# Performance work log

Hardware: AMD Instinct MI355X
Metric: run time of the kernel (lower is better)

Reference implementation:

```python
"""One inference step of a 2-layer hybrid decoder (gated DeltaNet / DSA sparse attention, interleaved),
serving a prompt group and a sample group with the same weights.

Trunk: 16 learned meta tokens are prepended to each prompt sequence. Layer i uses mixer (i mod 2):
  even layers: gated DeltaNet (combined in-projection -> short causal depthwise conv on q/k/v ->
               per-head decay gated delta rule, chunked with per-token causality -> gated RMSNorm -> out-proj)
  odd layers : DSA sparse attention (combined in-projection -> partial rotary -> lightning indexer
               I[t,s] = sum_h w[t,h] relu(q_idx[t,h].k_idx[s]) -> per-query top-k -> gathered GQA softmax)
Each mixer and each squared-ReLU MLP is wrapped in DeepNorm post-LN: x <- LN(alpha*x + f(x)).

Inputs:
  x_prompt (BATCH, SEQ, D_MODEL); x_sample (DEC_BATCH, DEC_SEQ, D_MODEL)
  state_gdn (N_GDN_LAYERS, DEC_BATCH, GDN_V_HEADS, GDN_HEAD_K, GDN_HEAD_V)   recurrent delta-rule matrix
  state_gdn_conv (N_GDN_LAYERS, DEC_BATCH, GDN_CONV_WIDTH-1, GDN_CONV_DIM) last pre-conv q/k/v rows
  cache_k, cache_v (N_DSA_LAYERS, N_POOL, PAGE_SIZE, ATT_KV_HEADS, ATT_HEAD_DIM) paged K/V (rotary applied)
  cache_idx_k (N_DSA_LAYERS, N_POOL, PAGE_SIZE, IDX_HEAD_DIM) paged indexer keys
  page_table (DEC_BATCH, PAST_LEN // PAGE_SIZE) int32 logical -> physical page
  then weights.
Output tuple:
  y_prompt (BATCH, SEQ, D_MODEL), y_sample (DEC_BATCH, DEC_SEQ, D_MODEL),
  gdn_state_prompt (N_GDN_LAYERS, BATCH, GDN_V_HEADS, GDN_HEAD_K, GDN_HEAD_V),
  gdn_conv_prompt (N_GDN_LAYERS, BATCH, GDN_CONV_WIDTH-1, GDN_CONV_DIM),
  gdn_state_sample (N_GDN_LAYERS, DEC_BATCH, GDN_V_HEADS, GDN_HEAD_K, GDN_HEAD_V),
  gdn_conv_sample (N_GDN_LAYERS, DEC_BATCH, GDN_CONV_WIDTH-1, GDN_CONV_DIM),
  k_prompt, v_prompt (N_DSA_LAYERS, BATCH, SEQ+N_META, ATT_KV_HEADS, ATT_HEAD_DIM),
  idx_k_prompt (N_DSA_LAYERS, BATCH, SEQ+N_META, IDX_HEAD_DIM),
  k_sample, v_sample (N_DSA_LAYERS, DEC_BATCH, DEC_SEQ, ATT_KV_HEADS, ATT_HEAD_DIM),
  idx_k_sample (N_DSA_LAYERS, DEC_BATCH, DEC_SEQ, IDX_HEAD_DIM)
"""
import math
import jax, jax.numpy as jnp
from jax import lax
import numpy as np

D_MODEL = 1024
BATCH = 4
SEQ = 4096
DEPTH = 2
DEC_BATCH = 128
DEC_SEQ = 4
PAST_LEN = 2048
PAGE_SIZE = 128

N_META = 16
D_FF = 4 * D_MODEL
LN_EPS = 1e-5
DEEPNORM_ALPHA = (2 * DEPTH) ** 0.25
DEEPNORM_BETA = (8 * DEPTH) ** -0.25
N_GDN_LAYERS = (DEPTH + 1) // 2
N_DSA_LAYERS = DEPTH // 2

GDN_K_HEADS = 8
GDN_V_HEADS = 16
GDN_HEAD_K = 128
GDN_HEAD_V = 128
GDN_KEY_DIM = GDN_K_HEADS * GDN_HEAD_K
GDN_VALUE_DIM = GDN_V_HEADS * GDN_HEAD_V
GDN_CONV_DIM = 2 * GDN_KEY_DIM + GDN_VALUE_DIM
GDN_CONV_WIDTH = 4
GDN_CHUNK = 64
GDN_IN_DIM = GDN_CONV_DIM + GDN_VALUE_DIM + 2 * GDN_V_HEADS
L2_EPS = 1e-6
RMS_EPS = 1e-6

ATT_HEADS = 8
ATT_KV_HEADS = 2
ATT_HEAD_DIM = 128
IDX_HEADS = 8
IDX_HEAD_DIM = 64
TOPK_MAX = 256
Q_BLOCK = 128
ROPE_THETA = 500000.0
ATT_ROT_DIM = ATT_HEAD_DIM // 4
IDX_ROT_DIM = IDX_HEAD_DIM // 4
DSA_SIZES = (ATT_HEADS * ATT_HEAD_DIM, ATT_KV_HEADS * ATT_HEAD_DIM, ATT_KV_HEADS * ATT_HEAD_DIM,
             IDX_HEADS * IDX_HEAD_DIM, IDX_HEAD_DIM, IDX_HEADS)
DSA_IN_DIM = sum(DSA_SIZES)


F32 = jnp.float32


def _layernorm(x, g, b):
    xf = x.astype(F32)
    mu = jnp.mean(xf, -1, keepdims=True)
    var = jnp.mean(jnp.square(xf - mu), -1, keepdims=True)
    return ((xf - mu) * lax.rsqrt(var + LN_EPS) * g.astype(F32) + b.astype(F32)).astype(x.dtype)


def _l2norm(x):
    xf = x.astype(F32)
    return xf * lax.rsqrt(jnp.sum(xf * xf, -1, keepdims=True) + L2_EPS)


def _rope_partial(x, pos, rot_dim):
    half = rot_dim // 2
    inv_freq = ROPE_THETA ** (-jnp.arange(half, dtype=F32) * 2.0 / rot_dim)
    ang = pos.astype(F32)[:, None] * inv_freq[None, :]
    cos = jnp.cos(ang)[:, None, :]
    sin = jnp.sin(ang)[:, None, :]
    xf = x.astype(F32)
    x1 = xf[..., :half]
    x2 = xf[..., half:rot_dim]
    out = jnp.concatenate([x1 * cos - x2 * sin, x2 * cos + x1 * sin, xf[..., rot_dim:]], -1)
    return out.astype(x.dtype)


def _sqrelu_mlp(x, w1, w2):
    return jnp.square(jax.nn.relu(x @ w1)) @ w2


def _gdn_project(x, w_in):
    proj = x @ w_in
    c0 = GDN_CONV_DIM
    c1 = c0 + GDN_VALUE_DIM
    mixed = proj[..., :c0]
    z = proj[..., c0:c1]
    b = proj[..., c1:c1 + GDN_V_HEADS]
    a = proj[..., c1 + GDN_V_HEADS:]
    return mixed, z, b, a


def _causal_conv_silu(xp, conv_w, T):
    out = xp[:, 0:T] * conv_w[0]
    for j in range(1, GDN_CONV_WIDTH):
        out = out + xp[:, j:j + T] * conv_w[j]
    return jax.nn.silu(out)


def _gdn_heads(mixed_c, b, a, a_log, dt_bias):
    B, T, _ = mixed_c.shape
    rep = GDN_V_HEADS // GDN_K_HEADS
    q = mixed_c[..., :GDN_KEY_DIM].reshape(B, T, GDN_K_HEADS, GDN_HEAD_K)
    k = mixed_c[..., GDN_KEY_DIM:2 * GDN_KEY_DIM].reshape(B, T, GDN_K_HEADS, GDN_HEAD_K)
    v = mixed_c[..., 2 * GDN_KEY_DIM:].reshape(B, T, GDN_V_HEADS, GDN_HEAD_V).astype(F32)
    q = jnp.repeat(_l2norm(q), rep, axis=2) * (GDN_HEAD_K ** -0.5)
    k = jnp.repeat(_l2norm(k), rep, axis=2)
    beta = jax.nn.sigmoid(b.astype(F32))
    g = -jnp.exp(a_log.astype(F32)) * jax.nn.softplus(a.astype(F32) + dt_bias.astype(F32))
    return q, k, v, beta, g


def _gdn_chunked(q, k, v, beta, g, s0):
    B, T, H, _ = q.shape
    dv = v.shape[-1]
    C = GDN_CHUNK
    N = T // C

    def to_chunks(t):
        return jnp.moveaxis(t.reshape((B, N, C) + t.shape[2:]), 3, 1)

    qc, kc, vc, bc = to_chunks(q), to_chunks(k), to_chunks(v), to_chunks(beta)
    gc = jnp.cumsum(to_chunks(g), axis=-1)
    tril = jnp.tril(jnp.ones((C, C), bool))
    strict = jnp.tril(jnp.ones((C, C), bool), -1)
    diff = gc[..., :, None] - gc[..., None, :]
    decay = jnp.where(tril, jnp.exp(jnp.where(tril, diff, 0.0)), 0.0)
    kk = jnp.einsum('bhncd,bhnsd->bhncs', kc, kc)
    a_mat = jnp.where(strict, kk * decay * bc[..., :, None], 0.0)
    eye = jnp.eye(C, dtype=F32)
    rhs = jnp.concatenate([vc * bc[..., None], kc * (bc * jnp.exp(gc))[..., None]], -1)
    sol = lax.linalg.triangular_solve(eye + a_mat, rhs, left_side=True, lower=True,
                                      unit_diagonal=True)
    u = sol[..., :dv]
    w = sol[..., dv:]
    qk = jnp.einsum('bhncd,bhnsd->bhncs', qc, kc) * decay
    qg = qc * jnp.exp(gc)[..., None]
    glast = gc[..., -1]
    kd = kc * jnp.exp(glast[..., None] - gc)[..., None]

    def step(S, xs):
        u_i, w_i, qg_i, qk_i, kd_i, gl_i = xs
        v_new = u_i - jnp.einsum('bhck,bhkv->bhcv', w_i, S)
        o = jnp.einsum('bhck,bhkv->bhcv', qg_i, S) + jnp.einsum('bhcs,bhsv->bhcv', qk_i, v_new)
        S = S * jnp.exp(gl_i)[..., None, None] + jnp.einsum('bhck,bhcv->bhkv', kd_i, v_new)
        return S, o

    xs = tuple(jnp.moveaxis(t, 2, 0) for t in (u, w, qg, qk, kd, glast))
    s_final, o = lax.scan(step, s0, xs)
    o = jnp.moveaxis(o, 0, 2).reshape(B, H, T, dv).transpose(0, 2, 1, 3)
    return o, s_final


def _gdn_output(o, z, norm_w, w_out, dtype):
    B, T = o.shape[:2]
    on = o * lax.rsqrt(jnp.mean(o * o, -1, keepdims=True) + RMS_EPS) * norm_w.astype(F32)
    zf = z.astype(F32).reshape(B, T, GDN_V_HEADS, GDN_HEAD_V)
    out = (on * jax.nn.silu(zf)).reshape(B, T, GDN_VALUE_DIM).astype(dtype)
    return out @ w_out


def _gdn_prompt(x, w_in, conv_w, a_log, dt_bias, norm_w, w_out):
    B, L, _ = x.shape
    mixed, z, b, a = _gdn_project(x, w_in)
    xp = jnp.concatenate([jnp.zeros((B, GDN_CONV_WIDTH - 1, GDN_CONV_DIM), mixed.dtype), mixed], 1)
    conv_tail = xp[:, -(GDN_CONV_WIDTH - 1):]
    q, k, v, beta, g = _gdn_heads(_causal_conv_silu(xp, conv_w, L), b, a, a_log, dt_bias)
    n_pad = (-N_META) % GDN_CHUNK
    n_tail = (-(n_pad + L)) % GDN_CHUNK

    def padt(t):
        return jnp.pad(t, ((0, 0), (n_pad, n_tail)) + ((0, 0),) * (t.ndim - 2))

    s0 = jnp.zeros((B, GDN_V_HEADS, GDN_HEAD_K, GDN_HEAD_V), F32)
    o, s_final = _gdn_chunked(padt(q), padt(k), padt(v), padt(beta), padt(g), s0)
    o = o[:, n_pad:n_pad + L]
    return _gdn_output(o, z, norm_w, w_out, x.dtype), s_final, conv_tail


def _gdn_sample(x, state, conv_state, w_in, conv_w, a_log, dt_bias, norm_w, w_out):
    B, T, _ = x.shape
    mixed, z, b, a = _gdn_project(x, w_in)
    xp = jnp.concatenate([conv_state.astype(mixed.dtype), mixed], 1)
    conv_new = xp[:, -(GDN_CONV_WIDTH - 1):]
    q, k, v, beta, g = _gdn_heads(_causal_conv_silu(xp, conv_w, T), b, a, a_log, dt_bias)

    def step(S, xs):
        q_t, k_t, v_t, b_t, g_t = xs
        S = S * jnp.exp(g_t)[..., None, None]
        delta = (v_t - jnp.einsum('bhk,bhkv->bhv', k_t, S)) * b_t[..., None]
        S = S + jnp.einsum('bhk,bhv->bhkv', k_t, delta)
        return S, jnp.einsum('bhk,bhkv->bhv', q_t, S)

    xs = tuple(jnp.moveaxis(t, 1, 0) for t in (q, k, v, beta, g))
    s_new, o = lax.scan(step, state.astype(F32), xs)
    o = jnp.moveaxis(o, 0, 1)
    return _gdn_output(o, z, norm_w, w_out, x.dtype), s_new, conv_new


def _dsa_project(x, pos, w_in, ik_g, ik_b):
    B, T, _ = x.shape
    splits = np.cumsum(DSA_SIZES)[:-1].tolist()
    q, k, v, iq, ik, iw = jnp.split(x @ w_in, splits, axis=-1)
    q = _rope_partial(q.reshape(B, T, ATT_HEADS, ATT_HEAD_DIM), pos, ATT_ROT_DIM)
    k = _rope_partial(k.reshape(B, T, ATT_KV_HEADS, ATT_HEAD_DIM), pos, ATT_ROT_DIM)
    v = v.reshape(B, T, ATT_KV_HEADS, ATT_HEAD_DIM)
    iq = _rope_partial(iq.reshape(B, T, IDX_HEADS, IDX_HEAD_DIM), pos, IDX_ROT_DIM)
    ik = _rope_partial(_layernorm(ik, ik_g, ik_b)[:, :, None, :], pos, IDX_ROT_DIM)[:, :, 0, :]
    iw = iw * (IDX_HEADS ** -0.5)
    return q, k, v, iq, ik, iw


def _index_topk(iq, iw, qpos, ik, topk):
    dots = jnp.einsum('bthd,bsd->bths', iq.astype(F32), ik.astype(F32))
    score = jnp.einsum('bth,bths->bts', iw.astype(F32), jax.nn.relu(dots)) * (IDX_HEAD_DIM ** -0.5)
    kpos = jnp.arange(ik.shape[1], dtype=jnp.int32)
    score = jnp.where(kpos[None, None, :] < N_META, jnp.inf, score)
    score = jnp.where(kpos[None, None, :] <= qpos[None, :, None], score, -jnp.inf)
    _, sel = lax.top_k(score, topk)
    valid = sel <= qpos[None, :, None]
    return sel, valid


def _sparse_attend(q, kg, vg, valid):
    B, T, H, Dh = q.shape
    G = H // ATT_KV_HEADS
    qg = q.reshape(B, T, ATT_KV_HEADS, G, Dh).astype(F32)
    s = jnp.einsum('bthgd,btkhd->bthgk', qg, kg.astype(F32)) * (Dh ** -0.5)
    s = jnp.where(valid[:, :, None, None, :], s, -jnp.inf)
    p = jax.nn.softmax(s, axis=-1)
    o = jnp.einsum('bthgk,btkhd->bthgd', p, vg.astype(F32))
    return o.reshape(B, T, H * Dh)


def _gather_rows(rows, sel):
    return jax.vmap(lambda r, s: r[s])(rows, sel)


def _dsa_prompt(x, w_in, ik_g, ik_b, w_o):
    B, L, _ = x.shape
    pos = jnp.arange(L, dtype=jnp.int32)
    q, k, v, iq, ik, iw = _dsa_project(x, pos, w_in, ik_g, ik_b)
    topk = min(TOPK_MAX, (L - N_META) // 4)
    n_blk = -(-L // Q_BLOCK)
    pad = n_blk * Q_BLOCK - L

    def padq(t):
        return jnp.pad(t, ((0, 0), (0, pad)) + ((0, 0),) * (t.ndim - 2))

    qp, iqp, iwp = padq(q), padq(iq), padq(iw)

    def block(i):
        s0 = i * Q_BLOCK
        qb = lax.dynamic_slice_in_dim(qp, s0, Q_BLOCK, axis=1)
        iqb = lax.dynamic_slice_in_dim(iqp, s0, Q_BLOCK, axis=1)
        iwb = lax.dynamic_slice_in_dim(iwp, s0, Q_BLOCK, axis=1)
        qpos = s0 + jnp.arange(Q_BLOCK, dtype=jnp.int32)
        sel, valid = _index_topk(iqb, iwb, qpos, ik, topk)
        return _sparse_attend(qb, _gather_rows(k, sel), _gather_rows(v, sel), valid)

    o = lax.map(block, jnp.arange(n_blk, dtype=jnp.int32))
    o = jnp.moveaxis(o, 0, 1).reshape(B, n_blk * Q_BLOCK, -1)[:, :L]
    return o.astype(x.dtype) @ w_o, k, v, ik


def _dsa_sample(x, cache_k, cache_v, cache_ik, page_table, w_in, ik_g, ik_b, w_o):
    B, T, _ = x.shape
    past = page_table.shape[1] * PAGE_SIZE
    pos = past + jnp.arange(T, dtype=jnp.int32)
    q, k, v, iq, ik, iw = _dsa_project(x, pos, w_in, ik_g, ik_b)
    ik_past = cache_ik[page_table].reshape(B, past, IDX_HEAD_DIM)
    ik_all = jnp.concatenate([ik_past.astype(ik.dtype), ik], 1)
    topk = min(TOPK_MAX, (past + T) // 4)
    sel, valid = _index_topk(iq, iw, pos, ik_all, topk)
    in_past = sel < past
    sp = jnp.minimum(sel, past - 1)
    phys = jax.vmap(lambda pt, s: pt[s])(page_table, sp // PAGE_SIZE)
    off = sp % PAGE_SIZE
    sn = jnp.clip(sel - past, 0, T - 1)

    def gather(pool, new):
        rows_past = pool[phys, off]
        rows_new = _gather_rows(new, sn)
        return jnp.where(in_past[..., None, None], rows_past.astype(new.dtype), rows_new)

    o = _sparse_attend(q, gather(cache_k, k), gather(cache_v, v), valid)
    return o.astype(x.dtype) @ w_o, k, v, ik


def setup_inputs(seed: int = 0) -> dict:
    key = jax.random.key(seed)
    ks = jax.random.split(key, 26)

    def nrm(kk, shape, scale=1.0):
        return jax.random.normal(kk, shape, F32) * scale

    n_pages = PAST_LEN // PAGE_SIZE
    n_used = DEC_BATCH * n_pages
    n_pool = n_used + (n_used + 3) // 4
    page_table = jax.random.permutation(ks[0], n_pool)[:n_used].reshape(DEC_BATCH, n_pages).astype(jnp.int32)
    ng, nd = N_GDN_LAYERS, N_DSA_LAYERS
    dt = jnp.exp(jax.random.uniform(ks[1], (ng, GDN_V_HEADS), F32, math.log(1e-3), math.log(1e-1)))
    return {
        "x_prompt": nrm(ks[2], (BATCH, SEQ, D_MODEL)),
        "x_sample": nrm(ks[3], (DEC_BATCH, DEC_SEQ, D_MODEL)),
        "state_gdn": nrm(ks[4], (ng, DEC_BATCH, GDN_V_HEADS, GDN_HEAD_K, GDN_HEAD_V), 0.2),
        "state_gdn_conv": nrm(ks[5], (ng, DEC_BATCH, GDN_CONV_WIDTH - 1, GDN_CONV_DIM)),
        "cache_k": nrm(ks[6], (nd, n_pool, PAGE_SIZE, ATT_KV_HEADS, ATT_HEAD_DIM)),
        "cache_v": nrm(ks[7], (nd, n_pool, PAGE_SIZE, ATT_KV_HEADS, ATT_HEAD_DIM)),
        "cache_idx_k": nrm(ks[8], (nd, n_pool, PAGE_SIZE, IDX_HEAD_DIM)),
        "page_table": page_table,
        "meta_tokens": nrm(ks[9], (N_META, D_MODEL)),
        "ln1_g": 1.0 + nrm(ks[10], (DEPTH, D_MODEL), 0.05),
        "ln1_b": nrm(ks[11], (DEPTH, D_MODEL), 0.02),
        "ln2_g": 1.0 + nrm(ks[12], (DEPTH, D_MODEL), 0.05),
        "ln2_b": nrm(ks[13], (DEPTH, D_MODEL), 0.02),
        "mlp_w1": nrm(ks[14], (DEPTH, D_MODEL, D_FF), D_MODEL ** -0.5),
        "mlp_w2": nrm(ks[15], (DEPTH, D_FF, D_MODEL), DEEPNORM_BETA * D_FF ** -0.5),
        "gdn_w_in": nrm(ks[16], (ng, D_MODEL, GDN_IN_DIM), D_MODEL ** -0.5),
        "gdn_conv_w": nrm(ks[17], (ng, GDN_CONV_WIDTH, GDN_CONV_DIM), GDN_CONV_WIDTH ** -0.5),
        "gdn_a_log": jnp.log(jax.random.uniform(ks[18], (ng, GDN_V_HEADS), F32, 1.0, 16.0)),
        "gdn_dt_bias": dt + jnp.log(-jnp.expm1(-dt)),
        "gdn_norm_w": 1.0 + nrm(ks[19], (ng, GDN_HEAD_V), 0.05),
        "gdn_w_out": nrm(ks[20], (ng, GDN_VALUE_DIM, D_MODEL), DEEPNORM_BETA * GDN_VALUE_DIM ** -0.5),
        "dsa_w_in": nrm(ks[21], (nd, D_MODEL, DSA_IN_DIM), D_MODEL ** -0.5),
        "dsa_ik_norm_g": 1.0 + nrm(ks[22], (nd, IDX_HEAD_DIM), 0.05),
        "dsa_ik_norm_b": nrm(ks[23], (nd, IDX_HEAD_DIM), 0.02),
        "dsa_w_o": nrm(ks[24], (nd, ATT_HEADS * ATT_HEAD_DIM, D_MODEL),
                       DEEPNORM_BETA * (ATT_HEADS * ATT_HEAD_DIM) ** -0.5),
    }


def reference(x_prompt, x_sample, state_gdn, state_gdn_conv, cache_k, cache_v, cache_idx_k, page_table,
              meta_tokens, ln1_g, ln1_b, ln2_g, ln2_b, mlp_w1, mlp_w2,
              gdn_w_in, gdn_conv_w, gdn_a_log, gdn_dt_bias, gdn_norm_w, gdn_w_out,
              dsa_w_in, dsa_ik_norm_g, dsa_ik_norm_b, dsa_w_o):
    B = x_prompt.shape[0]
    meta = jnp.broadcast_to(meta_tokens[None].astype(x_prompt.dtype), (B, N_META, D_MODEL))
    hp = jnp.concatenate([meta, x_prompt], 1)
    hs = x_sample
    gsp, gcp, gss, gcs = [], [], [], []
    kp, vp, ikp, ksm, vsm, iks = [], [], [], [], [], []
    for i in range(DEPTH):
        j = i // 2
        if i % 2 == 0:
            mp, s_p, c_p = _gdn_prompt(hp, gdn_w_in[j], gdn_conv_w[j], gdn_a_log[j], gdn_dt_bias[j],
                                       gdn_norm_w[j], gdn_w_out[j])
            ms, s_s, c_s = _gdn_sample(hs, state_gdn[j], state_gdn_conv[j], gdn_w_in[j], gdn_conv_w[j],
                                       gdn_a_log[j], gdn_dt_bias[j], gdn_norm_w[j], gdn_w_out[j])
            gsp.append(s_p.astype(state_gdn.dtype))
            gcp.append(c_p.astype(state_gdn_conv.dtype))
            gss.append(s_s.astype(state_gdn.dtype))
            gcs.append(c_s.astype(state_gdn_conv.dtype))
        else:
            mp, k_p, v_p, ik_p = _dsa_prompt(hp, dsa_w_in[j], dsa_ik_norm_g[j], dsa_ik_norm_b[j], dsa_w_o[j])
            ms, k_s, v_s, ik_s = _dsa_sample(hs, cache_k[j], cache_v[j], cache_idx_k[j], page_table,
                                             dsa_w_in[j], dsa_ik_norm_g[j], dsa_ik_norm_b[j], dsa_w_o[j])
            kp.append(k_p)
            vp.append(v_p)
            ikp.append(ik_p)
            ksm.append(k_s)
            vsm.append(v_s)
            iks.append(ik_s)
        hp = _layernorm(DEEPNORM_ALPHA * hp + mp, ln1_g[i], ln1_b[i])
        hs = _layernorm(DEEPNORM_ALPHA * hs + ms, ln1_g[i], ln1_b[i])
        hp = _layernorm(DEEPNORM_ALPHA * hp + _sqrelu_mlp(hp, mlp_w1[i], mlp_w2[i]), ln2_g[i], ln2_b[i])
        hs = _layernorm(DEEPNORM_ALPHA * hs + _sqrelu_mlp(hs, mlp_w1[i], mlp_w2[i]), ln2_g[i], ln2_b[i])
    y_prompt = hp[:, N_META:]
    return (y_prompt, hs, jnp.stack(gsp), jnp.stack(gcp), jnp.stack(gss), jnp.stack(gcs),
            jnp.stack(kp), jnp.stack(vp), jnp.stack(ikp), jnp.stack(ksm), jnp.stack(vsm), jnp.stack(iks))
```

## Files before the change

kernel.hip:

```cpp
#include <hip/hip_runtime.h>
#include <stdint.h>
#include <stdio.h>

#ifndef MEGA
#define MEGA 1
#endif

namespace {

typedef unsigned short bf16_t;
typedef short bf16x8 __attribute__((ext_vector_type(8)));
typedef float f32x4 __attribute__((ext_vector_type(4)));

constexpr int D = 1024, BATCH = 4, SEQ = 4096, NMETA = 16, LP = SEQ + NMETA;
constexpr int DB = 128, DS = 4, PAST = 2048;
constexpr int NPR = BATCH * LP;
constexpr int NSR = DB * DS;
constexpr int NT = NPR + NSR;
constexpr int MPAD = 17152;
constexpr int DFF = 4096;
constexpr int GIN = 6176, GIN_PAD = 6400;
constexpr int DIN = 2120, DIN_PAD = 2304;
constexpr int NTHR = 512;
constexpr int LPAD = 4160;
constexpr int LDS_BYTES = 150 * 1024;
constexpr float ALPHA = 1.4142135623730951f;

struct Params {
    const float *x_prompt, *x_sample, *state_gdn, *state_conv, *cache_k, *cache_v, *cache_ik;
    const int* page_table;
    const float *meta, *ln1_g, *ln1_b, *ln2_g, *ln2_b, *mlp_w1, *mlp_w2, *gdn_w_in, *gdn_conv_w, *gdn_a_log, *gdn_dt_bias,
        *gdn_norm_w, *gdn_w_out, *dsa_w_in, *dsa_ik_g, *dsa_ik_b, *dsa_w_o;
    float *y_prompt, *y_sample, *gs_prompt, *gc_prompt, *gs_sample, *gc_sample, *k_prompt, *v_prompt, *ik_prompt, *k_sample,
        *v_sample, *ik_sample;
    unsigned* bar;
    bf16_t *wt_gin, *wt_gout, *wt_w1, *wt_w2, *wt_din, *wt_do;
    bf16_t *hA, *hB;
    float* preln;
    bf16_t *mixed, *z;
    float* ba;
    bf16_t *gated, *act;
    float *p1, *qr, *iq, *iw;
    int* sel;
    bf16_t *g_negw, *g_qg, *g_kdT, *g_aqk;
    float *g_u, *g_dec;
    bf16_t* g_o;
    float* rope_tab;
    float* slab;
    bf16_t *q_b, *k_b, *vt_b, *iq_b, *ik_b;
    unsigned long long* maskT;
};

__device__ const double kInvFreq[16] = {1.0, 0.44036660267178046, 0.19392274474868576, 0.08539710028576561,
    0.03760603093086393, 0.016560440080994446, 0.007292664737217109, 0.003211445994752591, 0.001414213562373095,
    0.000622772421914596, 0.0002742481756762073, 0.00012076973741146504, 5.318295896944988e-05, 2.341999896140934e-05,
    1.031338537721246e-05, 4.5416704806078695e-06};

__device__ __forceinline__ float bf2f(bf16_t h) { return __uint_as_float(((unsigned)h) << 16); }
typedef __bf16 hwbf16x2 __attribute__((ext_vector_type(2)));
typedef float f32x2 __attribute__((ext_vector_type(2)));
typedef float f32x16 __attribute__((ext_vector_type(16)));
typedef unsigned u32x4 __attribute__((ext_vector_type(4)));
__device__ __forceinline__ unsigned pk2(float lo, float hi) {
    const f32x2 v = {lo, hi};
    return __builtin_bit_cast(unsigned, __builtin_convertvector(v, hwbf16x2));
}
__device__ __forceinline__ bf16_t f2bf(float f) { return (bf16_t)(pk2(f, 0.f) & 0xffffu); }
__device__ __forceinline__ void st_bf16x4(bf16_t* p, f32x4 v) {
    uint2 o; o.x = pk2(v[0], v[1]); o.y = pk2(v[2], v[3]);
    *(uint2*)p = o;
}
__device__ __forceinline__ f32x4 cvt_bf16x4(uint2 o) {
    f32x4 v; v[0] = __uint_as_float(o.x << 16); v[1] = __uint_as_float(o.x & 0xffff0000u);
    v[2] = __uint_as_float(o.y << 16); v[3] = __uint_as_float(o.y & 0xffff0000u);
    return v;
}
__device__ __forceinline__ f32x4 ld_bf16x4(const bf16_t* p) {
    uint2 o = *(const uint2*)p;
    f32x4 v; v[0] = __uint_as_float(o.x << 16); v[1] = __uint_as_float(o.x & 0xffff0000u);
    v[2] = __uint_as_float(o.y << 16); v[3] = __uint_as_float(o.y & 0xffff0000u);
    return v;
}
__device__ __forceinline__ float wave_sum(float v) {
#pragma unroll
    for (int o = 1; o < 64; o <<= 1) v += __shfl_xor(v, o);
    return v;
}
__device__ __forceinline__ float wave_max(float v) {
#pragma unroll
    for (int o = 1; o < 64; o <<= 1) v = fmaxf(v, __shfl_xor(v, o));
    return v;
}
__device__ __forceinline__ int wave_sum_i(int v) {
#pragma unroll
    for (int o = 1; o < 64; o <<= 1) v += __shfl_xor(v, o);
    return v;
}
__device__ __forceinline__ float silu(float x) { return x * __builtin_amdgcn_rcpf(1.f + __expf(-x)); }
__device__ __forceinline__ int tid_opaque() { int t = threadIdx.x; asm volatile("" : "+v"(t)); return t; }
__device__ __forceinline__ void lds_fence() { asm volatile("s_waitcnt lgkmcnt(0)" ::: "memory"); }

__device__ __forceinline__ void transpose_convert(const float* __restrict__ W, int K, int N, int Npad, bf16_t* __restrict__ WT, float* tile,
                                  int bid, int nb) {
    const int tid = tid_opaque();
    const int tk = K / 64, tn = Npad / 64;
    for (int it = bid; it < tk * tn; it += nb) {
        const int kb = it / tn, nbk = it % tn, k0 = kb * 64, n0 = nbk * 64;
#pragma unroll
        for (int i = 0; i < 8; ++i) {
            const int r = (tid >> 6) + 8 * i, c = tid & 63, n = n0 + c;
            tile[r * 65 + c] = (n < N) ? W[(size_t)(k0 + r) * N + n] : 0.f;
        }
        __syncthreads();
        {
            const int rn = tid >> 3, c8 = (tid & 7) * 8;
            const float* tp = tile + c8 * 65 + rn;
            uint4 o;
            o.x = pk2(tp[0], tp[65]); o.y = pk2(tp[2 * 65], tp[3 * 65]); o.z = pk2(tp[4 * 65], tp[5 * 65]); o.w = pk2(tp[6 * 65], tp[7 * 65]);
            *(uint4*)(WT + (size_t)(n0 + rn) * K + k0 + c8) = o;
        }
        __syncthreads();
    }
}

__device__ __forceinline__ void phase_prologue(const Params& p, char* smem, int bid, int nb) {
    float* tile = (float*)smem;
    transpose_convert(p.gdn_w_in, D, GIN, GIN_PAD, p.wt_gin, tile, bid, nb);
    transpose_convert(p.gdn_w_out, 2048, D, D, p.wt_gout, tile, bid, nb);
    transpose_convert(p.mlp_w1, D, DFF, DFF, p.wt_w1, tile, bid, nb);
    transpose_convert(p.mlp_w1 + (size_t)D * DFF, D, DFF, DFF, p.wt_w1 + (size_t)D * DFF, tile, bid, nb);
    transpose_convert(p.mlp_w2, DFF, D, D, p.wt_w2, tile, bid, nb);
    transpose_convert(p.mlp_w2 + (size_t)D * DFF, DFF, D, D, p.wt_w2 + (size_t)D * DFF, tile, bid, nb);
    transpose_convert(p.dsa_w_in, D, DIN, DIN_PAD, p.wt_din, tile, bid, nb);
    transpose_convert(p.dsa_w_o, D, D, D, p.wt_do, tile, bid, nb);
    for (int idx = bid * NTHR + tid_opaque(); idx < LP * 24; idx += nb * NTHR) {
        const int pos = idx / 24, f = idx % 24;
        const int fi = (f < 16) ? f : (f - 16) * 2;
        const double rev = (double)pos * kInvFreq[fi] * 0.15915494309189535;
        const float r = (float)(rev - floor(rev));
        p.rope_tab[idx * 2] = __builtin_amdgcn_cosf(r);
        p.rope_tab[idx * 2 + 1] = __builtin_amdgcn_sinf(r);
    }
    for (int idx = bid * NTHR + tid_opaque(); idx < MPAD * 256; idx += nb * NTHR) {
        const int row = idx >> 8, c4 = (idx & 255) * 4;
        f32x4 v = {0.f, 0.f, 0.f, 0.f};
        if (row < NPR) {
            const int b = row / LP, t = row % LP;
            const float* src = (t < NMETA) ? (p.meta + (size_t)t * D) : (p.x_prompt + ((size_t)b * SEQ + (t - NMETA)) * D);
            v = *(const f32x4*)(src + c4);
        } else if (row < NT) {
            v = *(const f32x4*)(p.x_sample + (size_t)(row - NPR) * D + c4);
        }
        st_bf16x4(p.hA + (size_t)row * D + c4, v);
    }
}

template <class Epi>
__device__ __forceinline__ void gemm_phase(const bf16_t* __restrict__ A, int lda, const bf16_t* __restrict__ Bt, int K, int Mtiles, int Ntiles,
                           const Epi& epi, char* smem, int bid, int nb) {
    bf16_t* As = (bf16_t*)smem;
    bf16_t* Bs = As + 256 * 72;
    const int tid = tid_opaque(), lane = tid & 63, wave = tid >> 6;
    const int wm = wave >> 1, wn = wave & 1;
    const int fr = lane & 15, fq = lane >> 4;
    const int ntiles = Mtiles * Ntiles;
    const int nk = K / 64;
    for (int tile = bid; tile < ntiles; tile += nb) {
        const int tm = tile % Mtiles, tn = tile / Mtiles;
        const bf16_t* Ag = A + (size_t)tm * 256 * lda;
        const bf16_t* Bg = Bt + (size_t)tn * 128 * K;
        f32x4 acc[4][4];
#pragma unroll
        for (int i = 0; i < 4; ++i)
#pragma unroll
            for (int j = 0; j < 4; ++j) acc[i][j] = (f32x4){0.f, 0.f, 0.f, 0.f};
        const int c0 = tid, c1 = tid + 512, c2 = tid + 1024, c3 = tid + 1536;
        const bf16_t* ga0 = Ag + (size_t)(c0 >> 3) * lda + (c0 & 7) * 8;
        const bf16_t* ga1 = Ag + (size_t)(c1 >> 3) * lda + (c1 & 7) * 8;
        const bf16_t* ga2 = Ag + (size_t)(c2 >> 3) * lda + (c2 & 7) * 8;
        const bf16_t* ga3 = Ag + (size_t)(c3 >> 3) * lda + (c3 & 7) * 8;
        const bf16_t* gb0 = Bg + (size_t)(c0 >> 3) * K + (c0 & 7) * 8;
        const bf16_t* gb1 = Bg + (size_t)(c1 >> 3) * K + (c1 & 7) * 8;
        bf16_t* sa0 = As + (c0 >> 3) * 72 + (c0 & 7) * 8;
        bf16_t* sa1 = As + (c1 >> 3) * 72 + (c1 & 7) * 8;
        bf16_t* sa2 = As + (c2 >> 3) * 72 + (c2 & 7) * 8;
        bf16_t* sa3 = As + (c3 >> 3) * 72 + (c3 & 7) * 8;
        bf16_t* sb0 = Bs + (c0 >> 3) * 72 + (c0 & 7) * 8;
        bf16_t* sb1 = Bs + (c1 >> 3) * 72 + (c1 & 7) * 8;
        uint4 ra0 = *(const uint4*)ga0, ra1 = *(const uint4*)ga1, ra2 = *(const uint4*)ga2, ra3 = *(const uint4*)ga3;
        uint4 rb0 = *(const uint4*)gb0, rb1 = *(const uint4*)gb1;
        *(uint4*)sa0 = ra0; *(uint4*)sa1 = ra1; *(uint4*)sa2 = ra2; *(uint4*)sa3 = ra3; *(uint4*)sb0 = rb0; *(uint4*)sb1 = rb1;
        __syncthreads();
        for (int kt = 0; kt < nk; ++kt) {
            const bool more = (kt + 1 < nk);
            if (more) {
                const int k0 = (kt + 1) * 64;
                ra0 = *(const uint4*)(ga0 + k0); ra1 = *(const uint4*)(ga1 + k0); ra2 = *(const uint4*)(ga2 + k0); ra3 = *(const uint4*)(ga3 + k0);
                rb0 = *(const uint4*)(gb0 + k0); rb1 = *(const uint4*)(gb1 + k0);
            }
#pragma unroll
            for (int kk = 0; kk < 2; ++kk) {
                bf16x8 af[4], bfr[4];
#pragma unroll
                for (int i = 0; i < 4; ++i) af[i] = *(const bf16x8*)(As + (wm * 64 + i * 16 + fr) * 72 + kk * 32 + fq * 8);
#pragma unroll
                for (int j = 0; j < 4; ++j) bfr[j] = *(const bf16x8*)(Bs + (wn * 64 + j * 16 + fr) * 72 + kk * 32 + fq * 8);
#pragma unroll
                for (int i = 0; i < 4; ++i)
#pragma unroll
                    for (int j = 0; j < 4; ++j) acc[i][j] = __builtin_amdgcn_mfma_f32_16x16x32_bf16(bfr[j], af[i], acc[i][j], 0, 0, 0);
            }
            __syncthreads();
            if (more) {
                *(uint4*)sa0 = ra0; *(uint4*)sa1 = ra1; *(uint4*)sa2 = ra2; *(uint4*)sa3 = ra3; *(uint4*)sb0 = rb0; *(uint4*)sb1 = rb1;
                __syncthreads();
            }
        }
#pragma unroll
        for (int i = 0; i < 4; ++i)
#pragma unroll
            for (int j = 0; j < 4; ++j) {
                const int row = tm * 256 + wm * 64 + i * 16 + fr, col = tn * 128 + wn * 64 + j * 16 + fq * 4;
                epi(row, col, acc[i][j]);
            }
    }
}

namespace pg8 {
#define PG8_LAS __attribute__((address_space(3)))
constexpr int BM = 256, BK = 64, HALF = 128, HTB = HALF * BK * 2  , STAGE_BYTES = 8 * HTB, NXCD = 8, WGM = 8;
__device__ __forceinline__ int lds_byte(int r, int c) { const int st = (r >> 4) * 2 + (c >> 5), rr = r & 15, cc = c & 31, ob = rr * 64 + cc * 2; return st * 1024 + (ob ^ (((ob >> 9) & 1) << 5)); }
__device__ __forceinline__ void stage_rc(int b, int& R, int& C) { const int st = b / 1024, sb = b % 1024, swz = sb ^ (((sb >> 9) & 1) << 5); R = (st >> 1) * 16 + swz / 64; C = (st & 1) * 32 + (swz % 64) / 2; }
struct Unit { int pm, pn, pk; };
struct Gemm { const bf16_t* A; const bf16_t* Bt; int K; int splits; };
struct StaticOrder {
    int nM, nN, nNr, pm0, nwg, G, c;
    __device__ void init(int nM_, int nNr_, int splits, int pm0_, int G_, int c_) { nM = nM_; nNr = nNr_; nN = nNr_ * splits; pm0 = pm0_; nwg = nM * nN; G = G_; c = c_; }
    __device__ bool next(int i, Unit& u) const {
        const long L = (long)i * G + c; if (L >= nwg) return false;
        int wgid = (int)L; { const int q = nwg / NXCD, r = nwg % NXCD, xcd = wgid % NXCD, off = wgid / NXCD; wgid = (xcd < r ? xcd * (q + 1) : r * (q + 1) + (xcd - r) * q) + off; }
        const int nig = WGM * nN, gid = wgid / nig, fm = gid * WGM, gsz = (nM - fm) < WGM ? (nM - fm) : WGM;
        const int pnv = (wgid % nig) / gsz;
        u.pm = pm0 + fm + ((wgid % nig) % gsz); u.pn = pnv % nNr; u.pk = pnv / nNr; return true;
    }
};
template <class Epi>
__device__ __forceinline__ void gemm_phase(PG8_LAS unsigned char* lds, const Gemm g, const StaticOrder& S, const Epi& E) {
    const int tid = tid_opaque(), wid = __builtin_amdgcn_readfirstlane(tid >> 6), lane = tid & 63, wr = wid >> 2, wc = wid & 3, fr = lane & 15, fq = lane >> 4;
    const int K = g.K, Kp = K / g.splits, nt = Kp / BK;
    unsigned voffA[2], voffB[2];
#pragma unroll
    for (int i = 0; i < 2; ++i) { int R, C; stage_rc(tid * 16 + i * 8192, R, C); voffA[i] = (unsigned)(R * K + C) * 2u; voffB[i] = voffA[i]; }
    const size_t kstep = (size_t)(BK * 2);
    const size_t hstep = (size_t)HALF * K * 2;
    const size_t tstep = 2 * hstep;
    const size_t pstep = (size_t)Kp * 2;
    const unsigned ldsw = (unsigned)wid * 1024u;
    const int aoff = lds_byte(wr * 64 + fr, fq * 8), boff = lds_byte(wc * 32 + fr, fq * 8);
#define PG8_SA(b, h) (((b) * 2 + (h)) * HTB)
#define PG8_SB(b, h) ((4 + (b) * 2 + (h)) * HTB)
#define PG8_STAGE(bufoff, gbase, voff) do { _Pragma("unroll") for (int _i = 0; _i < 2; ++_i) \
        __builtin_amdgcn_global_load_lds((const unsigned*)((const char*)(gbase) + (voff)[_i]), (PG8_LAS unsigned*)(lds + (bufoff) + ldsw + _i * 8192), 16, 0, 0); } while (0)
#define PG8_LDA(dst, b, h) do { _Pragma("unroll") for (int m = 0; m < 4; ++m) _Pragma("unroll") for (int k = 0; k < 2; ++k) dst[m][k] = *(const PG8_LAS bf16x8*)(lds + PG8_SA(b, h) + aoff + m * 2048 + k * 1024); } while (0)
#define PG8_LDB(dst, b, h) do { _Pragma("unroll") for (int n = 0; n < 2; ++n) _Pragma("unroll") for (int k = 0; k < 2; ++k) dst[n][k] = *(const PG8_LAS bf16x8*)(lds + PG8_SB(b, h) + boff + n * 2048 + k * 1024); } while (0)
#define PG8_MMA(ai, bj, At, Bt) do { __builtin_amdgcn_s_setprio(1); _Pragma("unroll") for (int m = 0; m < 4; ++m) _Pragma("unroll") for (int n = 0; n < 2; ++n) _Pragma("unroll") for (int k = 0; k < 2; ++k) \
        acc[ai][bj][m][n] = __builtin_amdgcn_mfma_f32_16x16x32_bf16(Bt[n][k], At[m][k], acc[ai][bj][m][n], 0, 0, 0); __builtin_amdgcn_s_setprio(0); } while (0)
#define PG8_WAIT_V(n) asm volatile("s_waitcnt vmcnt(" #n ")" ::: "memory")
#define PG8_WAIT_L(n) asm volatile("s_waitcnt lgkmcnt(" #n ")" ::: "memory")
#define PG8_BAR __builtin_amdgcn_s_barrier()
#define PG8_SCHED __builtin_amdgcn_sched_barrier(0)
    Unit cur, nxt; int ui = 0;
    if (!S.next(0, cur)) return;
    f32x4 acc[2][2][4][2];
#pragma unroll
    for (int a = 0; a < 2; ++a)
#pragma unroll
        for (int b = 0; b < 2; ++b)
#pragma unroll
            for (int m = 0; m < 4; ++m)
#pragma unroll
                for (int n = 0; n < 2; ++n) acc[a][b][m][n] = (f32x4){0.f, 0.f, 0.f, 0.f};
    bf16x8 At[4][2], B0[2][2], B1[2][2];
    const char* cA = (const char*)g.A + (size_t)cur.pm * tstep + (size_t)cur.pk * pstep; const char* cB = (const char*)g.Bt + (size_t)cur.pn * tstep + (size_t)cur.pk * pstep;
    PG8_STAGE(PG8_SB(0, 0), cB, voffB); PG8_STAGE(PG8_SA(0, 0), cA, voffA); PG8_STAGE(PG8_SB(0, 1), cB + hstep, voffB); PG8_STAGE(PG8_SA(0, 1), cA + hstep, voffA);
    if (wr == 1) PG8_BAR;
    PG8_WAIT_V(4); PG8_BAR;
    PG8_STAGE(PG8_SB(1, 0), cB + kstep, voffB); PG8_STAGE(PG8_SA(1, 0), cA + kstep, voffA); PG8_STAGE(PG8_SB(1, 1), cB + hstep + kstep, voffB);
    PG8_WAIT_V(6); PG8_BAR;
    for (;;) {
        const bool has_next = S.next(ui + 1, nxt);
        const char* nA = has_next ? (const char*)g.A + (size_t)nxt.pm * tstep + (size_t)nxt.pk * pstep : cA; const char* nB = has_next ? (const char*)g.Bt + (size_t)nxt.pn * tstep + (size_t)nxt.pk * pstep : cB;
        for (int t = 0; t < nt; t += 2) {
            const bool last = (t == nt - 2);
            const char* a1 = cA + (size_t)(t + 1) * kstep;
            const char* a2 = last ? nA : cA + (size_t)(t + 2) * kstep; const char* b2 = last ? nB : cB + (size_t)(t + 2) * kstep;
            const char* a3 = a2 + kstep; const char* b3 = b2 + kstep;
            PG8_LDB(B0, 0, 0); PG8_SCHED; PG8_LDA(At, 0, 0); PG8_STAGE(PG8_SA(1, 1), a1 + hstep, voffA);
            PG8_WAIT_L(8); PG8_BAR; PG8_WAIT_L(0); PG8_MMA(0, 0, At, B0); PG8_BAR; PG8_SCHED;
            PG8_LDB(B1, 0, 1); PG8_STAGE(PG8_SB(0, 0), b2, voffB);
            PG8_BAR; PG8_WAIT_L(0); PG8_MMA(0, 1, At, B1); PG8_BAR;
            PG8_LDA(At, 0, 1); PG8_STAGE(PG8_SA(0, 0), a2, voffA);
            PG8_BAR; PG8_WAIT_L(0); PG8_MMA(1, 0, At, B0); PG8_BAR; PG8_SCHED;
            PG8_STAGE(PG8_SB(0, 1), b2 + hstep, voffB);
            PG8_WAIT_V(6); PG8_BAR; PG8_MMA(1, 1, At, B1); PG8_BAR;
            PG8_LDB(B0, 1, 0); PG8_SCHED; PG8_LDA(At, 1, 0); PG8_STAGE(PG8_SA(0, 1), a2 + hstep, voffA);
            PG8_WAIT_L(8); PG8_BAR; PG8_WAIT_L(0); PG8_MMA(0, 0, At, B0); PG8_BAR; PG8_SCHED;
            PG8_LDB(B1, 1, 1); PG8_STAGE(PG8_SB(1, 0), b3, voffB);
            PG8_BAR; PG8_WAIT_L(0); PG8_MMA(0, 1, At, B1); PG8_BAR;
            PG8_LDA(At, 1, 1); PG8_STAGE(PG8_SA(1, 0), a3, voffA);
            PG8_BAR; PG8_WAIT_L(0); PG8_MMA(1, 0, At, B0); PG8_BAR; PG8_SCHED;
            PG8_STAGE(PG8_SB(1, 1), b3 + hstep, voffB);
            PG8_WAIT_V(6); PG8_BAR; PG8_MMA(1, 1, At, B1); PG8_BAR;
        }
#pragma unroll
        for (int ai = 0; ai < 2; ++ai)
#pragma unroll
            for (int m = 0; m < 4; ++m)
#pragma unroll
                for (int bj = 0; bj < 2; ++bj)
#pragma unroll
                    for (int n = 0; n < 2; ++n)
                        E(cur.pm * BM + ai * HALF + wr * 64 + m * 16 + fr, cur.pn * BM + bj * HALF + wc * 32 + n * 16 + 4 * fq, acc[ai][bj][m][n], cur.pk);
        if (!has_next) break;
#pragma unroll
        for (int a = 0; a < 2; ++a)
#pragma unroll
            for (int b = 0; b < 2; ++b)
#pragma unroll
                for (int m = 0; m < 4; ++m)
#pragma unroll
                    for (int n = 0; n < 2; ++n) acc[a][b][m][n] = (f32x4){0.f, 0.f, 0.f, 0.f};
        cur = nxt; cA = nA; cB = nB; ++ui;
    }
    PG8_WAIT_V(0);
    if (wr == 0) PG8_BAR;
    PG8_BAR;
#undef PG8_SA
#undef PG8_SB
#undef PG8_STAGE
#undef PG8_LDA
#undef PG8_LDB
#undef PG8_MMA
#undef PG8_WAIT_V
#undef PG8_WAIT_L
#undef PG8_BAR
#undef PG8_SCHED
}
}

template <class Epi>
__device__ __forceinline__ void gemm_big(const bf16_t* A, int K, const bf16_t* Bt, int Npad, const Epi& e, char* smem, int bid, int nb) {
    pg8::StaticOrder S; S.init(MPAD / 256, Npad / 256, 1, 0, nb, bid);
    pg8::gemm_phase((PG8_LAS unsigned char*)smem, pg8::Gemm{A, Bt, K, 1}, S, e);
}
template <class Epi1, class Epi2>
__device__ __forceinline__ void gemm_n1024(const bf16_t* A, int K, const bf16_t* Bt, const Epi1& e1, const Epi2& e2, int splits, char* smem, int bid, int nb) {
    pg8::StaticOrder S; S.init(64, 4, 1, 0, nb, bid);
    pg8::gemm_phase((PG8_LAS unsigned char*)smem, pg8::Gemm{A, Bt, K, 1}, S, e1);
    pg8::StaticOrder S2; S2.init(3, 4, splits, 64, nb, bid);
    pg8::gemm_phase((PG8_LAS unsigned char*)smem, pg8::Gemm{A, Bt, K, splits}, S2, e2);
}

struct EpiGdnIn {
    bf16_t *mixed, *z; float* ba;
    __device__ __forceinline__ void operator()(int row, int col, f32x4 v, int = 0) const {
        if (col < 4096) st_bf16x4(mixed + (size_t)row * 4096 + col, v);
        else if (col < 6144) st_bf16x4(z + (size_t)row * 2048 + (col - 4096), v);
        else if (col < 6176) *(f32x4*)(ba + (size_t)row * 32 + (col - 6144)) = v;
    }
};
struct EpiResid {
    float* out; const bf16_t* h;
    __device__ __forceinline__ void operator()(int row, int col, f32x4 v, int = 0) const {
        const f32x4 r = ld_bf16x4(h + (size_t)row * D + col);
        *(f32x4*)(out + (size_t)row * D + col) = v + r * ALPHA;
    }
};
struct EpiSlab {
    float* slab;
    __device__ __forceinline__ void operator()(int row, int col, f32x4 v, int pk) const {
        *(f32x4*)(slab + ((size_t)pk * 768 + (row - 16384)) * D + col) = v;
    }
};
struct EpiRelu2 {
    bf16_t* act;
    __device__ __forceinline__ void operator()(int row, int col, f32x4 v, int = 0) const {
#pragma unroll
        for (int e = 0; e < 4; ++e) { const float r = fmaxf(v[e], 0.f); v[e] = r * r; }
        st_bf16x4(act + (size_t)row * DFF + col, v);
    }
};
struct EpiF32 {
    float* out; int ld;
    __device__ __forceinline__ void operator()(int row, int col, f32x4 v, int = 0) const { *(f32x4*)(out + (size_t)row * ld + col) = v; }
};

__device__ __forceinline__ void ln_phase(const float* X, const float* __restrict__ g, const float* __restrict__ bta, bf16_t* Hout,
                         float* yp, float* ys, const float* slab, int splits, const bf16_t* hres, int bid, int nb) {
    const int tid_ = tid_opaque(); const int lane = tid_ & 63, wave = tid_ >> 6;
    f32x4 gv[4], bv[4];
#pragma unroll
    for (int j = 0; j < 4; ++j) { gv[j] = *(const f32x4*)(g + j * 256 + lane * 4); bv[j] = *(const f32x4*)(bta + j * 256 + lane * 4); }
    for (int row = bid * 8 + wave; row < NT; row += nb * 8) {
        f32x4 v[4]; float s = 0.f;
        if (row < 16384) {
#pragma unroll
            for (int j = 0; j < 4; ++j) v[j] = *(const f32x4*)(X + (size_t)row * D + j * 256 + lane * 4);
        } else {
#pragma unroll
            for (int j = 0; j < 4; ++j) v[j] = ld_bf16x4(hres + (size_t)row * D + j * 256 + lane * 4) * ALPHA;
            for (int pk = 0; pk < splits; ++pk) {
                const float* sp = slab + ((size_t)pk * 768 + (row - 16384)) * D + lane * 4;
#pragma unroll
                for (int j = 0; j < 4; ++j) v[j] += *(const f32x4*)(sp + j * 256);
            }
        }
#pragma unroll
        for (int j = 0; j < 4; ++j) s += (v[j][0] + v[j][1]) + (v[j][2] + v[j][3]);
        const float mean = wave_sum(s) * (1.f / D);
        float s2 = 0.f;
#pragma unroll
        for (int j = 0; j < 4; ++j) { v[j] = v[j] - mean; s2 += (v[j][0] * v[j][0] + v[j][1] * v[j][1]) + (v[j][2] * v[j][2] + v[j][3] * v[j][3]); }
        const float rstd = rsqrtf(wave_sum(s2) * (1.f / D) + 1e-5f);
        float* yo = nullptr;
        if (yp) {
            if (row < NPR) { const int b = row / LP, t = row % LP; if (t >= NMETA) yo = yp + ((size_t)b * SEQ + (t - NMETA)) * D; }
            else yo = ys + (size_t)(row - NPR) * D;
        }
#pragma unroll
        for (int j = 0; j < 4; ++j) {
            const f32x4 o = v[j] * rstd * gv[j] + bv[j];
            if (Hout) st_bf16x4(Hout + (size_t)row * D + j * 256 + lane * 4, o);
            if (yo) *(f32x4*)(yo + j * 256 + lane * 4) = o;
        }
    }
}

__device__ __forceinline__ void gdn_sample_pass(const Params& p, char* smem, int pass, int tid) {
    float* sq = (float*)smem;
    float* sk = sq + 256;
    float* part = sk + 256;
    float* part2 = part + 16;
    const int lane = tid & 63, wave = tid >> 6, ug = wave >> 2, wq = wave & 3;
    const int half = lane >> 5, v = wq * 32 + (lane & 31);
    const int u = pass * 2 + ug, b = u >> 4, h = u & 15, kh = h >> 1;
    const size_t row0 = (size_t)NPR + (size_t)b * DS;
    float S[64];
    {
        const float* Sp = p.state_gdn + ((size_t)(b * 16 + h) * 128 + half * 64) * 128 + v;
#pragma unroll
        for (int k = 0; k < 64; ++k) S[k] = Sp[(size_t)k * 128];
    }
    const float Aexp = __expf(p.gdn_a_log[h]);
    const float dtb = p.gdn_dt_bias[h];
    const float nw = p.gdn_norm_w[v];
    const int chA = (half ? 1024 : 0) + kh * 128 + v, chv = 2048 + h * 128 + v;
    float cA[4], cv[4];
#pragma unroll
    for (int j = 0; j < 4; ++j) { cA[j] = p.gdn_conv_w[j * 4096 + chA]; cv[j] = p.gdn_conv_w[j * 4096 + chv]; }
    float xA[7], xv[7];
#pragma unroll
    for (int i = 0; i < 3; ++i) {
        const float* cs = p.state_conv + ((size_t)b * 3 + i) * 4096;
        xA[i] = cs[chA]; xv[i] = cs[chv];
    }
#pragma unroll
    for (int i = 0; i < 4; ++i) {
        const bf16_t* mr = p.mixed + (row0 + i) * 4096;
        xA[3 + i] = bf2f(mr[chA]); xv[3 + i] = bf2f(mr[chv]);
    }
    float* sqg = sq + ug * 128;
    float* skg = sk + ug * 128;
    float* pg = part + ug * 8;
    float* pg2 = part2 + ug * 4;
    const float* kmine = skg + half * 64;
    const float* qmine = sqg + half * 64;
#pragma unroll
    for (int t = 0; t < DS; ++t) {
        const float yA = silu(xA[t] * cA[0] + xA[t + 1] * cA[1] + xA[t + 2] * cA[2] + xA[t + 3] * cA[3]);
        const float yv = silu(xv[t] * cv[0] + xv[t + 1] * cv[1] + xv[t + 2] * cv[2] + xv[t + 3] * cv[3]);
        (half ? skg : sqg)[v] = yA;
        float ssA = yA * yA;
#pragma unroll
        for (int o = 1; o < 32; o <<= 1) ssA += __shfl_xor(ssA, o);
        if ((lane & 31) == 0) pg[wq * 2 + half] = ssA;
        __syncthreads();
        const float qn = rsqrtf((pg[0] + pg[2]) + (pg[4] + pg[6]) + 1e-6f) * 0.08838834764831845f;
        const float kn = rsqrtf((pg[1] + pg[3]) + (pg[5] + pg[7]) + 1e-6f);
        const float* bap = p.ba + (row0 + t) * 32;
        const float beta = 1.f / (1.f + __expf(-bap[h]));
        const float aa = bap[16 + h] + dtb;
        const float sp = (aa > 20.f) ? aa : log1pf(__expf(aa));
        const float dec = __expf(-Aexp * sp);
        float kS0 = 0.f, kS1 = 0.f;
#pragma unroll
        for (int k = 0; k < 64; k += 4) {
            const f32x4 kk = *(const f32x4*)(kmine + k);
            S[k] *= dec; S[k + 1] *= dec; S[k + 2] *= dec; S[k + 3] *= dec;
            kS0 += kk[0] * S[k]; kS1 += kk[1] * S[k + 1]; kS0 += kk[2] * S[k + 2]; kS1 += kk[3] * S[k + 3];
        }
        float kS = kS0 + kS1;
        kS += __shfl_xor(kS, 32);
        const float delta = (yv - kS * kn) * beta * kn;
        float o0 = 0.f, o1 = 0.f;
#pragma unroll
        for (int k = 0; k < 64; k += 4) {
            const f32x4 kk = *(const f32x4*)(kmine + k);
            const f32x4 qq = *(const f32x4*)(qmine + k);
            S[k] += kk[0] * delta; S[k + 1] += kk[1] * delta; S[k + 2] += kk[2] * delta; S[k + 3] += kk[3] * delta;
            o0 += qq[0] * S[k]; o1 += qq[1] * S[k + 1]; o0 += qq[2] * S[k + 2]; o1 += qq[3] * S[k + 3];
        }
        float o = o0 + o1;
        o = (o + __shfl_xor(o, 32)) * qn;
        float s3 = o * o;
#pragma unroll
        for (int x = 1; x < 32; x <<= 1) s3 += __shfl_xor(s3, x);
        if (lane == 0) pg2[wq] = s3;
        __syncthreads();
        if (half == 0) {
            const float rms = rsqrtf(((pg2[0] + pg2[1]) + (pg2[2] + pg2[3])) * (1.f / 128.f) + 1e-6f);
            const float zz = bf2f(p.z[(row0 + t) * 2048 + h * 128 + v]);
            p.gated[(row0 + t) * 2048 + h * 128 + v] = f2bf(o * rms * nw * silu(zz));
        }
    }
    {
        float* So = p.gs_sample + ((size_t)(b * 16 + h) * 128 + half * 64) * 128 + v;
#pragma unroll
        for (int k = 0; k < 64; ++k) So[(size_t)k * 128] = S[k];
    }
    __syncthreads();
}

#define MFMA32(a, b, c) __builtin_amdgcn_mfma_f32_32x32x16_bf16((a), (b), (c), 0, 0, 0)
constexpr int NCH = 65;
constexpr int NCU = BATCH * 16 * NCH;
__device__ __forceinline__ int crow(int reg, int hh) { return (reg & 3) + 8 * (reg >> 2) + 4 * hh; }
__device__ __forceinline__ bf16x8 pack_step(const f32x16& x, int s) {
    u32x4 q;
    q[0] = pk2(x[8 * s + 0], x[8 * s + 1]); q[1] = pk2(x[8 * s + 2], x[8 * s + 3]);
    q[2] = pk2(x[8 * s + 4], x[8 * s + 5]); q[3] = pk2(x[8 * s + 6], x[8 * s + 7]);
    return __builtin_bit_cast(bf16x8, q);
}
__device__ __forceinline__ bf16x8 frag_perm(const bf16_t* p0) {
    const uint2 lo = *(const uint2*)p0, hi = *(const uint2*)(p0 + 8);
    u32x4 q; q[0] = lo.x; q[1] = lo.y; q[2] = hi.x; q[3] = hi.y;
    return __builtin_bit_cast(bf16x8, q);
}

__device__ __forceinline__ void gdn_stageA(const Params& p, char* smem0, int bid, int nb) {
    const int tid = tid_opaque(), lane = tid & 63, wave = tid >> 6;
    for (int idx = bid * NTHR + tid; idx < (BATCH + DB) * 3 * 4096; idx += nb * NTHR) {
        const int c = idx & 4095, r = (idx >> 12) % 3, b = idx / (3 * 4096);
        if (b < BATCH) p.gc_prompt[idx] = bf2f(p.mixed[((size_t)b * LP + (LP - 3) + r) * 4096 + c]);
        else { const int bs = b - BATCH; p.gc_sample[(size_t)(bs * 3 + r) * 4096 + c] = bf2f(p.mixed[((size_t)NPR + bs * 4 + 1 + r) * 4096 + c]); }
    }
    for (int u = bid; u < NCU; u += nb) {
        unsigned zofs = 0; asm volatile("" : "+v"(zofs));
        char* smem = smem0 + zofs;
        bf16_t* Qb = (bf16_t*)smem;
        bf16_t* Kb = Qb + 64 * 136;
        float* RHS = (float*)(Kb + 64 * 136);
        float* Am = RHS + 64 * 256;
        float* sbeta = Am + 64 * 68;
        float* sgc = sbeta + 64;
        float* segc = sgc + 64;
        float* sekd = segc + 64;
        float* srk = sekd + 64;
        const int h = u & 15, n = (u >> 4) % NCH, b = u / (16 * NCH);
        const int kh = h >> 1;
        const size_t su = (size_t)((b * 16 + h) * NCH + n);
        const int t0 = n * 64;
        if (wave < 6) {
            const int part = wave >> 1, half = wave & 1;
            const int cq = lane & 31, tsub = lane >> 5;
            const int tl0 = 32 * half + 16 * tsub;
            const int chb = ((part == 0) ? (kh * 128) : (part == 1) ? (1024 + kh * 128) : (2048 + h * 128)) + cq * 4;
            f32x4 cw[4];
#pragma unroll
            for (int j = 0; j < 4; ++j) cw[j] = *(const f32x4*)(p.gdn_conv_w + j * 4096 + chb);
            uint2 xr[19];
#pragma unroll
            for (int i = 0; i < 19; ++i) {
                const int t = t0 + tl0 - 3 + i;
                if (t >= 0 && t < LP) xr[i] = *(const uint2*)(p.mixed + ((size_t)b * LP + t) * 4096 + chb);
                else xr[i] = make_uint2(0u, 0u);
            }
#pragma unroll
            for (int hb = 0; hb < 2; ++hb) {
                f32x4 yv[8];
                float ssv[8];
#pragma unroll
                for (int i8 = 0; i8 < 8; ++i8) {
                    const int i = hb * 8 + i8;
                    const f32x4 a = cvt_bf16x4(xr[i]) * cw[0] + cvt_bf16x4(xr[i + 1]) * cw[1] + cvt_bf16x4(xr[i + 2]) * cw[2] + cvt_bf16x4(xr[i + 3]) * cw[3];
                    const bool valid = (t0 + tl0 + i) < LP;
#pragma unroll
                    for (int e2 = 0; e2 < 4; ++e2) yv[i8][e2] = valid ? silu(a[e2]) : 0.f;
                    ssv[i8] = (yv[i8][0] * yv[i8][0] + yv[i8][1] * yv[i8][1]) + (yv[i8][2] * yv[i8][2] + yv[i8][3] * yv[i8][3]);
                }
                if (part < 2) {
#pragma unroll
                    for (int o = 1; o < 32; o <<= 1)
#pragma unroll
                        for (int i8 = 0; i8 < 8; ++i8) ssv[i8] += __shfl_xor(ssv[i8], o);
                }
#pragma unroll
                for (int i8 = 0; i8 < 8; ++i8) {
                    const int c = tl0 + hb * 8 + i8;
                    f32x4 y = yv[i8];
                    if (part < 2) {
                        const float nrm = rsqrtf(ssv[i8] + 1e-6f) * ((part == 0) ? 0.08838834764831845f : 1.f);
                        y = y * nrm;
                        if (part == 0) st_bf16x4(Qb + c * 136 + cq * 4, y);
                        else { st_bf16x4(Kb + c * 136 + cq * 4, y); *(f32x4*)(RHS + c * 256 + 128 + cq * 4) = y; }
                    } else {
                        *(f32x4*)(RHS + c * 256 + cq * 4) = y;
                    }
                }
            }
        } else if (wave == 6) {
            const int c = lane, t = t0 + c;
            float beta = 0.f, g = 0.f;
            if (t < LP) {
                const float* bap = p.ba + ((size_t)b * LP + t) * 32;
                beta = 1.f / (1.f + __expf(-bap[h]));
                const float aa = bap[16 + h] + p.gdn_dt_bias[h];
                const float sp = (aa > 20.f) ? aa : log1pf(__expf(aa));
                g = -__expf(p.gdn_a_log[h]) * sp;
            }
            float gc = g;
#pragma unroll
            for (int o = 1; o < 64; o <<= 1) { const float v = __shfl_up(gc, o); if (lane >= o) gc += v; }
            const float glast = __shfl(gc, 63);
            sbeta[c] = beta; sgc[c] = gc; segc[c] = __expf(gc); sekd[c] = __expf(glast - gc); srk[c] = beta * __expf(gc);
            if (lane == 0) p.g_dec[su] = __expf(glast);
        }
        __syncthreads();
        {
            const int which = wave >> 2, ti = (wave >> 1) & 1, tj = wave & 1;
            const int r = lane & 31, hh = lane >> 5;
            f32x16 acc;
#pragma unroll
            for (int i = 0; i < 16; ++i) acc[i] = 0.f;
            const bf16_t* Ap = Kb + (32 * ti + r) * 136 + 8 * hh;
            const bf16_t* Bp = (which ? Qb : Kb) + (32 * tj + r) * 136 + 8 * hh;
#pragma unroll
            for (int ks = 0; ks < 8; ++ks) acc = MFMA32(*(const bf16x8*)(Ap + 16 * ks), *(const bf16x8*)(Bp + 16 * ks), acc);
            const int c = 32 * tj + r;
            const float gcc = sgc[c], bc = sbeta[c];
            if (which == 0) {
#pragma unroll
                for (int reg = 0; reg < 16; ++reg) {
                    const int cp = 32 * ti + crow(reg, hh);
                    const float dcy = __expf(fminf(gcc - sgc[cp], 0.f));
                    Am[c * 68 + cp] = (cp < c) ? (bc * acc[reg] * dcy) : 0.f;
                }
            } else {
                bf16_t* aq = p.g_aqk + su * 4096 + (size_t)c * 64;
#pragma unroll
                for (int g4 = 0; g4 < 4; ++g4) {
                    const int cp0 = 32 * ti + 8 * g4 + 4 * hh;
                    f32x4 v;
#pragma unroll
                    for (int e2 = 0; e2 < 4; ++e2) {
                        const int cp = cp0 + e2;
                        const float dcy = __expf(fminf(gcc - sgc[cp], 0.f));
                        v[e2] = (cp <= c) ? (acc[4 * g4 + e2] * dcy) : 0.f;
                    }
                    st_bf16x4(aq + cp0, v);
                }
            }
        }
        __syncthreads();
        if (wave < 4) {
            const int col = 64 * wave + lane;
            const float* rs = sbeta + __builtin_amdgcn_readfirstlane((wave < 2) ? 0 : 256);
            float x[64];
#pragma unroll
            for (int i = 0; i < 64; ++i) x[i] = RHS[i * 256 + col] * rs[i];
#pragma unroll
            for (int i0 = 0; i0 < 64; i0 += 4) {
                float a0 = x[i0], a1 = x[i0 + 1], a2 = x[i0 + 2], a3 = x[i0 + 3];
#pragma unroll
                for (int j4 = 0; j4 < i0; j4 += 4) {
                    const f32x4 r0 = *(const f32x4*)(Am + (i0) * 68 + j4), r1 = *(const f32x4*)(Am + (i0 + 1) * 68 + j4);
                    const f32x4 r2 = *(const f32x4*)(Am + (i0 + 2) * 68 + j4), r3 = *(const f32x4*)(Am + (i0 + 3) * 68 + j4);
                    a0 -= r0[0] * x[j4]; a1 -= r1[0] * x[j4]; a2 -= r2[0] * x[j4]; a3 -= r3[0] * x[j4];
                    a0 -= r0[1] * x[j4 + 1]; a1 -= r1[1] * x[j4 + 1]; a2 -= r2[1] * x[j4 + 1]; a3 -= r3[1] * x[j4 + 1];
                    a0 -= r0[2] * x[j4 + 2]; a1 -= r1[2] * x[j4 + 2]; a2 -= r2[2] * x[j4 + 2]; a3 -= r3[2] * x[j4 + 2];
                    a0 -= r0[3] * x[j4 + 3]; a1 -= r1[3] * x[j4 + 3]; a2 -= r2[3] * x[j4 + 3]; a3 -= r3[3] * x[j4 + 3];
                    if ((j4 & 12) == 12) asm volatile("" ::: "memory");
                }
                const f32x4 t1 = *(const f32x4*)(Am + (i0 + 1) * 68 + i0), t2 = *(const f32x4*)(Am + (i0 + 2) * 68 + i0), t3 = *(const f32x4*)(Am + (i0 + 3) * 68 + i0);
                a1 -= t1[0] * a0;
                a2 -= t2[0] * a0; a2 -= t2[1] * a1;
                a3 -= t3[0] * a0; a3 -= t3[1] * a1; a3 -= t3[2] * a2;
                x[i0] = a0; x[i0 + 1] = a1; x[i0 + 2] = a2; x[i0 + 3] = a3;
                asm volatile("" ::: "memory");
            }
            if (wave < 2) {
                float* up = p.g_u + su * 8192 + col;
#pragma unroll
                for (int i = 0; i < 64; ++i) up[i * 128] = x[i];
            } else {
                bf16_t* wp = p.g_negw + su * 8192 + (col - 128);
#pragma unroll
                for (int i = 0; i < 64; ++i) wp[i * 128] = f2bf(-x[i]);
            }
        } else {
            const int t2 = tid - 256;
#pragma unroll
            for (int it = 0; it < 4; ++it) {
                const int chk = t2 + 256 * it, c = chk >> 4, d0 = (chk & 15) * 8;
                const float e = segc[c];
                const uint4 raw = *(const uint4*)(Qb + c * 136 + d0);
                uint4 o;
                o.x = pk2(__uint_as_float(raw.x << 16) * e, __uint_as_float(raw.x & 0xffff0000u) * e);
                o.y = pk2(__uint_as_float(raw.y << 16) * e, __uint_as_float(raw.y & 0xffff0000u) * e);
                o.z = pk2(__uint_as_float(raw.z << 16) * e, __uint_as_float(raw.z & 0xffff0000u) * e);
                o.w = pk2(__uint_as_float(raw.w << 16) * e, __uint_as_float(raw.w & 0xffff0000u) * e);
                *(uint4*)(p.g_qg + su * 8192 + c * 128 + d0) = o;
            }
#pragma unroll
            for (int it = 0; it < 4; ++it) {
                const int item = t2 + 256 * it, d = item & 127, c0 = (item >> 7) * 8;
                float v[8];
#pragma unroll
                for (int i = 0; i < 8; ++i) v[i] = bf2f(Kb[(c0 + i) * 136 + d]) * sekd[c0 + i];
                uint4 o; o.x = pk2(v[0], v[1]); o.y = pk2(v[2], v[3]); o.z = pk2(v[4], v[5]); o.w = pk2(v[6], v[7]);
                *(uint4*)(p.g_kdT + su * 8192 + d * 64 + c0) = o;
            }
        }
        __syncthreads();
    }
}

constexpr int GB_NW = 0, GB_QG = 64 * 136, GB_KD = 2 * 64 * 136, GB_AQ = 2 * 64 * 136 + 128 * 72, GB_ELEMS = 2 * 64 * 136 + 128 * 72 + 64 * 72;
__device__ __forceinline__ void gdn_chain(const Params& p, char* smem, int b, int h) {
    bf16_t* lds = (bf16_t*)smem;
    const int tid = tid_opaque(), lane = tid & 63, wave = tid >> 6;
    const int r = lane & 31, hh = lane >> 5;
    const size_t su0 = (size_t)(b * 16 + h) * NCH;
    const bool loader = wave >= 4;
    const int t2 = tid - 256;
    uint4 sa0, sa1, sa2, sa3, sa4, sa5, sa6, sa7, sa8, sa9, sa10, sa11, sa12, sa13;
    uint4 sb0, sb1, sb2, sb3, sb4, sb5, sb6, sb7, sb8, sb9, sb10, sb11, sb12, sb13;
    f32x16 S[4], un0, un1;
#pragma unroll
    for (int i = 0; i < 4; ++i)
#pragma unroll
        for (int j = 0; j < 16; ++j) S[i][j] = 0.f;
    const int ch0 = t2, ch1 = t2 + 256, ch2 = t2 + 512, ch3 = t2 + 768;
#define GB_GLOAD(P, n_) do { const size_t su_ = su0 + (n_); \
        const bf16_t* a_ = p.g_negw + su_ * 8192; const bf16_t* b_ = p.g_qg + su_ * 8192; const bf16_t* c_ = p.g_kdT + su_ * 8192; const bf16_t* d_ = p.g_aqk + su_ * 4096; \
        P##0 = *(const uint4*)(a_ + (size_t)ch0 * 8); P##1 = *(const uint4*)(a_ + (size_t)ch1 * 8); P##2 = *(const uint4*)(a_ + (size_t)ch2 * 8); P##3 = *(const uint4*)(a_ + (size_t)ch3 * 8); \
        P##4 = *(const uint4*)(b_ + (size_t)ch0 * 8); P##5 = *(const uint4*)(b_ + (size_t)ch1 * 8); P##6 = *(const uint4*)(b_ + (size_t)ch2 * 8); P##7 = *(const uint4*)(b_ + (size_t)ch3 * 8); \
        P##8 = *(const uint4*)(c_ + (size_t)ch0 * 8); P##9 = *(const uint4*)(c_ + (size_t)ch1 * 8); P##10 = *(const uint4*)(c_ + (size_t)ch2 * 8); P##11 = *(const uint4*)(c_ + (size_t)ch3 * 8); \
        P##12 = *(const uint4*)(d_ + (size_t)ch0 * 8); P##13 = *(const uint4*)(d_ + (size_t)ch1 * 8); } while (0)
#define GB_SSTORE(P, buf_) do { bf16_t* q_ = (buf_); \
        *(uint4*)(q_ + GB_NW + (ch0 >> 4) * 136 + (ch0 & 15) * 8) = P##0; *(uint4*)(q_ + GB_NW + (ch1 >> 4) * 136 + (ch1 & 15) * 8) = P##1; \
        *(uint4*)(q_ + GB_NW + (ch2 >> 4) * 136 + (ch2 & 15) * 8) = P##2; *(uint4*)(q_ + GB_NW + (ch3 >> 4) * 136 + (ch3 & 15) * 8) = P##3; \
        *(uint4*)(q_ + GB_QG + (ch0 >> 4) * 136 + (ch0 & 15) * 8) = P##4; *(uint4*)(q_ + GB_QG + (ch1 >> 4) * 136 + (ch1 & 15) * 8) = P##5; \
        *(uint4*)(q_ + GB_QG + (ch2 >> 4) * 136 + (ch2 & 15) * 8) = P##6; *(uint4*)(q_ + GB_QG + (ch3 >> 4) * 136 + (ch3 & 15) * 8) = P##7; \
        *(uint4*)(q_ + GB_KD + (ch0 >> 3) * 72 + (ch0 & 7) * 8) = P##8; *(uint4*)(q_ + GB_KD + (ch1 >> 3) * 72 + (ch1 & 7) * 8) = P##9; \
        *(uint4*)(q_ + GB_KD + (ch2 >> 3) * 72 + (ch2 & 7) * 8) = P##10; *(uint4*)(q_ + GB_KD + (ch3 >> 3) * 72 + (ch3 & 7) * 8) = P##11; \
        *(uint4*)(q_ + GB_AQ + (ch0 >> 3) * 72 + (ch0 & 7) * 8) = P##12; *(uint4*)(q_ + GB_AQ + (ch1 >> 3) * 72 + (ch1 & 7) * 8) = P##13; } while (0)
#define GB_ULOAD(n_) do { const float* up_ = p.g_u + (su0 + (n_)) * 8192 + 32 * wave + r; \
        _Pragma("unroll") for (int reg_ = 0; reg_ < 16; ++reg_) { un0[reg_] = up_[(crow(reg_, hh)) * 128]; un1[reg_] = up_[(32 + crow(reg_, hh)) * 128]; } } while (0)
    if (loader) {
        bf16_t* buf0 = lds;
        bf16_t* buf1 = lds + GB_ELEMS;
        GB_GLOAD(sa, 0); GB_SSTORE(sa, buf0);
        GB_GLOAD(sa, 1);
        __syncthreads();
        for (int n = 0; n < NCH; n += 2) {
            if (n + 2 < NCH) { GB_GLOAD(sb, n + 2); }
            if (n + 1 < NCH) { GB_SSTORE(sa, buf1); }
            __syncthreads();
            if (n + 1 >= NCH) break;
            if (n + 3 < NCH) { GB_GLOAD(sa, n + 3); }
            if (n + 2 < NCH) { GB_SSTORE(sb, buf0); }
            __syncthreads();
        }
    } else {
        GB_ULOAD(0);
        float dec_next = p.g_dec[su0];
        __syncthreads();
        for (int n = 0; n < NCH; ++n) {
            unsigned zofs = 0; asm volatile("" : "+v"(zofs));
            bf16_t* cur = lds + (n & 1) * GB_ELEMS + zofs;
            const bool more = (n + 1 < NCH);
            const float dec = dec_next;
            if (more) dec_next = p.g_dec[su0 + n + 1];
            f32x16 vn[2], o[2];
            vn[0] = un0; vn[1] = un1;
#pragma unroll
            for (int j = 0; j < 16; ++j) { o[0][j] = 0.f; o[1][j] = 0.f; }
            if (more) { GB_ULOAD(n + 1); }
#pragma unroll
            for (int kt = 0; kt < 4; ++kt)
#pragma unroll
                for (int s = 0; s < 2; ++s) {
                    const bf16x8 sb = pack_step(S[kt], s);
                    const int k0 = 32 * kt + 16 * s + 4 * hh;
#pragma unroll
                    for (int ct = 0; ct < 2; ++ct) {
                        vn[ct] = MFMA32(frag_perm(cur + GB_NW + (32 * ct + r) * 136 + k0), sb, vn[ct]);
                        o[ct] = MFMA32(frag_perm(cur + GB_QG + (32 * ct + r) * 136 + k0), sb, o[ct]);
                    }
                }
            bf16x8 vb[2][2];
#pragma unroll
            for (int ct = 0; ct < 2; ++ct)
#pragma unroll
                for (int s = 0; s < 2; ++s) vb[ct][s] = pack_step(vn[ct], s);
#pragma unroll
            for (int s = 0; s < 2; ++s) {
                o[0] = MFMA32(frag_perm(cur + GB_AQ + (r) * 72 + 16 * s + 4 * hh), vb[0][s], o[0]);
                o[1] = MFMA32(frag_perm(cur + GB_AQ + (32 + r) * 72 + 16 * s + 4 * hh), vb[0][s], o[1]);
                o[1] = MFMA32(frag_perm(cur + GB_AQ + (32 + r) * 72 + 32 + 16 * s + 4 * hh), vb[1][s], o[1]);
            }
#pragma unroll
            for (int dt = 0; dt < 4; ++dt) {
                S[dt] = S[dt] * dec;
#pragma unroll
                for (int ckt = 0; ckt < 2; ++ckt)
#pragma unroll
                    for (int s = 0; s < 2; ++s)
                        S[dt] = MFMA32(frag_perm(cur + GB_KD + (32 * dt + r) * 72 + 32 * ckt + 16 * s + 4 * hh), vb[ckt][s], S[dt]);
            }
#pragma unroll
            for (int ct = 0; ct < 2; ++ct)
#pragma unroll
                for (int reg = 0; reg < 16; ++reg) {
                    const int t = 64 * n + 32 * ct + crow(reg, hh);
                    if (t < LP) p.g_o[(((size_t)b * LP + t) * 16 + h) * 128 + 32 * wave + r] = f2bf(o[ct][reg]);
                }
            __syncthreads();
        }
    }
    if (!loader) {
#pragma unroll
        for (int dt = 0; dt < 4; ++dt)
#pragma unroll
            for (int reg = 0; reg < 16; ++reg)
                p.gs_prompt[((size_t)(b * 16 + h) * 128 + 32 * dt + crow(reg, hh)) * 128 + 32 * wave + r] = S[dt][reg];
    }
    __syncthreads();
}

__device__ __forceinline__ void gdn_seq_phase(const Params& p, char* smem, int bid, int nb, int rep = 0) {
    if (bid < 64) gdn_chain(p, smem, bid >> 4, bid & 15);
    int* slot = (int*)(smem + LDS_BYTES - 32);
    const int tid = tid_opaque();
    for (;;) {
        if (threadIdx.x == 0) *slot = (int)atomicAdd(p.bar + 3520 + 16 * rep, 1u);
        __syncthreads();
        const int u = *slot;
        __syncthreads();
        if (u >= DB * 16 / 2) break;
        gdn_sample_pass(p, smem, u, tid_opaque());
    }
}

__device__ __forceinline__ void gdn_gate_phase(const Params& p, int bid, int nb) {
    const int tid_ = tid_opaque(); const int lane = tid_ & 63, wave = tid_ >> 6;
    const int sub = lane >> 4, l16 = lane & 15;
    f32x4 nw0 = *(const f32x4*)(p.gdn_norm_w + l16 * 8), nw1 = *(const f32x4*)(p.gdn_norm_w + l16 * 8 + 4);
    for (int it4 = bid * 8 + wave; it4 < NPR * 4; it4 += nb * 8) {
        const size_t off = ((size_t)it4 * 4 + sub) * 128 + l16 * 8;
        const uint4 ov = *(const uint4*)(p.g_o + off);
        const uint4 zv = *(const uint4*)(p.z + off);
        const f32x4 o0 = cvt_bf16x4(make_uint2(ov.x, ov.y)), o1 = cvt_bf16x4(make_uint2(ov.z, ov.w));
        const f32x4 z0 = cvt_bf16x4(make_uint2(zv.x, zv.y)), z1 = cvt_bf16x4(make_uint2(zv.z, zv.w));
        float ss = ((o0[0] * o0[0] + o0[1] * o0[1]) + (o0[2] * o0[2] + o0[3] * o0[3])) + ((o1[0] * o1[0] + o1[1] * o1[1]) + (o1[2] * o1[2] + o1[3] * o1[3]));
#pragma unroll
        for (int x = 1; x < 16; x <<= 1) ss += __shfl_xor(ss, x);
        const float rms = rsqrtf(ss * (1.f / 128.f) + 1e-6f);
        uint4 g;
        g.x = pk2(o0[0] * rms * nw0[0] * silu(z0[0]), o0[1] * rms * nw0[1] * silu(z0[1]));
        g.y = pk2(o0[2] * rms * nw0[2] * silu(z0[2]), o0[3] * rms * nw0[3] * silu(z0[3]));
        g.z = pk2(o1[0] * rms * nw1[0] * silu(z1[0]), o1[1] * rms * nw1[1] * silu(z1[1]));
        g.w = pk2(o1[2] * rms * nw1[2] * silu(z1[2]), o1[3] * rms * nw1[3] * silu(z1[3]));
        *(uint4*)(p.gated + off) = g;
    }
}

__device__ __forceinline__ void rope4(const float* tab, int fi, f32x4 x, f32x4 partner, bool first, f32x4& o) {
    const f32x4 t0 = *(const f32x4*)(tab + fi * 2), t1 = *(const f32x4*)(tab + fi * 2 + 4);
    const float sg = first ? -1.f : 1.f;
    o[0] = x[0] * t0[0] + sg * partner[0] * t0[1];
    o[1] = x[1] * t0[2] + sg * partner[1] * t0[3];
    o[2] = x[2] * t1[0] + sg * partner[2] * t1[1];
    o[3] = x[3] * t1[2] + sg * partner[3] * t1[3];
}
__device__ __forceinline__ void dsa_post_phase(const Params& p, char* smem, int bid, int nb) {
    bf16_t* vt = (bf16_t*)smem;
    for (int u = bid; u < BATCH * 65 + 8; u += nb) {
        const int tid = tid_opaque(); const int lane = tid & 63, wave = tid >> 6;
        const bool prompt = u < BATCH * 65;
        const int b = prompt ? (u / 65) : 0, t0 = prompt ? (u % 65) * 64 : 0;
        for (int r8 = 0; r8 < 8; ++r8) {
            const int tl = wave * 8 + r8;
            const int t = t0 + tl;
            const bool rvalid = prompt ? (t < LP) : true;
            const int row = prompt ? (b * LP + t) : (NPR + (u - BATCH * 65) * 64 + tl);
            if (!rvalid) {
                for (int e = lane; e < 256; e += 64) vt[e * 72 + tl] = 0;
                continue;
            }
            const float* P = p.p1 + (size_t)row * DIN_PAD;
            const int pos = prompt ? t : (PAST + ((row - NPR) & 3));
            const float* tab = p.rope_tab + (size_t)pos * 48;
            float* kout = prompt ? (p.k_prompt + (size_t)row * 256) : (p.k_sample + (size_t)(row - NPR) * 256);
            float* vout = prompt ? (p.v_prompt + (size_t)row * 256) : (p.v_sample + (size_t)(row - NPR) * 256);
#pragma unroll
            for (int j = 0; j < 5; ++j) {
                const int e0 = (lane + 64 * j) * 4, d0 = e0 & 127;
                f32x4 x = *(const f32x4*)(P + e0);
                if (d0 < 32) {
                    const bool first = d0 < 16;
                    const f32x4 pr = *(const f32x4*)(P + (first ? e0 + 16 : e0 - 16));
                    rope4(tab, d0 & 15, x, pr, first, x);
                }
                if (j < 4) {
                    if (prompt) st_bf16x4(p.q_b + (size_t)row * 1024 + e0, x * 0.12751743f);
                    else *(f32x4*)(p.qr + (size_t)row * 1024 + e0) = x;
                } else {
                    const int ek = e0 - 1024;
                    *(f32x4*)(kout + ek) = x;
                    if (prompt) st_bf16x4(p.k_b + ((size_t)(b * 2 + (ek >> 7)) * LPAD + t) * 128 + d0, x);
                }
            }
            {
                const int e0 = lane * 4;
                const f32x4 x = *(const f32x4*)(P + 1280 + e0);
                *(f32x4*)(vout + e0) = x;
                if (prompt) {
#pragma unroll
                    for (int i = 0; i < 4; ++i) vt[(e0 + i) * 72 + tl] = f2bf(x[i]);
                }
            }
#pragma unroll
            for (int j = 0; j < 2; ++j) {
                const int e0 = (lane + 64 * j) * 4, d0 = e0 & 63;
                f32x4 x = *(const f32x4*)(P + 1536 + e0);
                if (d0 < 16) {
                    const bool first = d0 < 8;
                    const f32x4 pr = *(const f32x4*)(P + 1536 + (first ? e0 + 8 : e0 - 8));
                    rope4(tab, 16 + (d0 & 7), x, pr, first, x);
                }
                if (prompt) st_bf16x4(p.iq_b + (size_t)row * 512 + e0, x);
                else *(f32x4*)(p.iq + (size_t)row * 512 + e0) = x;
            }
            {
                const float x = P[2048 + lane];
                const float mu = wave_sum(x) * (1.f / 64.f);
                const float dv = x - mu;
                const float var = wave_sum(dv * dv) * (1.f / 64.f);
                const float xn = dv * rsqrtf(var + 1e-5f) * p.dsa_ik_g[lane] + p.dsa_ik_b[lane];
                const float other = __shfl_xor(xn, 8);
                float o = xn;
                if (lane < 16) {
                    const float c = tab[(16 + (lane & 7)) * 2], s = tab[(16 + (lane & 7)) * 2 + 1];
                    if (lane < 8) o = xn * c - other * s; else o = xn * c + other * s;
                }
                float* io = prompt ? (p.ik_prompt + (size_t)row * 64) : (p.ik_sample + (size_t)(row - NPR) * 64);
                io[lane] = o;
                if (prompt) p.ik_b[((size_t)b * LPAD + t) * 64 + lane] = f2bf(o);
            }
            if (lane < 8) p.iw[(size_t)row * 8 + lane] = P[2112 + lane] * 0.35355339059327373f;
        }
        __syncthreads();
        if (prompt) {
#pragma unroll
            for (int i = 0; i < 4; ++i) {
                const int ch = tid + 512 * i, rr = ch >> 3, c8 = (ch & 7) * 8;
                const uint4 v = *(const uint4*)(vt + rr * 72 + c8);
                *(uint4*)(p.vt_b + ((size_t)(b * 2 + (rr >> 7)) * 128 + (rr & 127)) * LPAD + t0 + c8) = v;
            }
        }
        __syncthreads();
    }
    for (int idx = bid * NTHR + tid_opaque(); idx < BATCH * (LPAD - LP) * 256; idx += nb * NTHR) {
        const int c = idx & 255, tp = (idx >> 8) % (LPAD - LP), bb = idx / ((LPAD - LP) * 256);
        const int t = LP + tp, kvh = c >> 7, d = c & 127;
        p.k_b[((size_t)(bb * 2 + kvh) * LPAD + t) * 128 + d] = 0;
        if (c < 64) p.ik_b[((size_t)bb * LPAD + t) * 64 + c] = 0;
        if (c < 65) p.maskT[((size_t)bb * 65 + c) * LPAD + t] = (c == 0) ? 1ull : 0ull;
    }
}

__device__ __forceinline__ const float* ik_row(const Params& p, bool prompt, int b, int s) {
    if (prompt) return p.ik_prompt + ((size_t)b * LP + s) * 64;
    if (s < PAST) { const int pg = p.page_table[b * 16 + (s >> 7)]; return p.cache_ik + ((size_t)pg * 128 + (s & 127)) * 64; }
    return p.ik_sample + ((size_t)b * DS + (s - PAST)) * 64;
}
__device__ __forceinline__ const float* kv_row(const float* own_p, const float* own_s, const float* cache, const int* page_table,
                                               bool prompt, int b, int s) {
    if (prompt) return own_p + ((size_t)b * LP + s) * 256;
    if (s < PAST) { const int pg = page_table[b * 16 + (s >> 7)]; return cache + ((size_t)pg * 128 + (s & 127)) * 256; }
    return own_s + ((size_t)b * DS + (s - PAST)) * 256;
}

template <bool PROMPT, int NREG>
__device__ __forceinline__ void select_emit(const float* sc, int qpos, int lane, unsigned long long* maskcol, int* selrow) {
    const unsigned long long ltmask = (1ull << lane) - 1ull;
    unsigned key[NREG];
    unsigned kmax = 0u, kmin = 0xffffffffu;
#pragma unroll
    for (int j = 0; j < NREG; ++j) {
        const int s = j * 64 + lane;
        const bool cand = (s >= 16 && s <= qpos);
        const float x = cand ? sc[s] : -INFINITY;
        const unsigned u = __float_as_uint(x);
        key[j] = (u & 0x80000000u) ? ~u : (u | 0x80000000u);
        kmax = max(kmax, key[j]);
        kmin = min(kmin, cand ? key[j] : 0xffffffffu);
    }
#pragma unroll
    for (int o = 1; o < 64; o <<= 1) { kmax = max(kmax, (unsigned)__shfl_xor((int)kmax, o)); kmin = min(kmin, (unsigned)__shfl_xor((int)kmin, o)); }
    unsigned lo = kmin, hi = kmax;
    bool exact = false;
    while (lo < hi) {
        const unsigned mid = lo + ((hi - lo) >> 1) + ((hi - lo) & 1u);
        int c = 0;
#pragma unroll
        for (int j = 0; j < NREG; ++j) c += __popcll(__ballot(key[j] >= mid));
        if (c >= 240) { lo = mid; if (c == 240) { exact = true; break; } } else hi = mid - 1u;
    }
    const unsigned T = lo;
    if (!PROMPT) { if (lane < 16) selrow[lane] = lane; }
    int base = 16;
    unsigned long long myword = 0ull, word64 = 0ull;
    if (exact) {
#pragma unroll
        for (int j = 0; j < NREG; ++j) {
            const bool take = key[j] >= T;
            unsigned long long m = __ballot(take);
            if (PROMPT) {
                if (j == 0) m |= 0xFFFFull;
                if (j < 64) { if (lane == j) myword = m; } else word64 = m;
            } else {
                if (take) selrow[base + __popcll(m & ltmask)] = j * 64 + lane;
                base += __popcll(m);
            }
        }
    } else {
        int cgt = 0;
#pragma unroll
        for (int j = 0; j < NREG; ++j) cgt += __popcll(__ballot(key[j] > T));
        const int need_eq = 240 - cgt;
        int erun = 0;
#pragma unroll
        for (int j = 0; j < NREG; ++j) {
            const bool gt = key[j] > T, eq = key[j] == T;
            const unsigned long long meq = __ballot(eq);
            const int rank = erun + __popcll(meq & ltmask);
            const bool take = gt || (eq && rank < need_eq);
            unsigned long long m = __ballot(take);
            if (PROMPT) {
                if (j == 0) m |= 0xFFFFull;
                if (j < 64) { if (lane == j) myword = m; } else word64 = m;
            } else {
                if (take) selrow[base + __popcll(m & ltmask)] = j * 64 + lane;
                base += __popcll(m);
            }
            erun += __popcll(meq);
        }
    }
    if (PROMPT) {
        if (NREG == 65) { maskcol[(size_t)lane * LPAD] = myword; if (lane == 0) maskcol[(size_t)64 * LPAD] = word64; }
        else { if (lane < NREG) maskcol[(size_t)lane * LPAD] = myword; else if (lane < 64) maskcol[(size_t)lane * LPAD] = 0ull; if (lane == 0) maskcol[(size_t)64 * LPAD] = 0ull; }
    }
}

__device__ __forceinline__ bf16x8 ld_f32x8_bf16(const float* p) {
    const f32x4 a = *(const f32x4*)p, b = *(const f32x4*)(p + 4);
    u32x4 q; q[0] = pk2(a[0], a[1]); q[1] = pk2(a[2], a[3]); q[2] = pk2(b[0], b[1]); q[3] = pk2(b[2], b[3]);
    return __builtin_bit_cast(bf16x8, q);
}
__device__ __forceinline__ void indexer_sample_unit(const Params& p, float* sc, int b, int tid) {
    const int lane = tid & 63, wave = tid >> 6;
    const int r = lane & 31, hh = lane >> 5;
    bf16x8 af[4];
    {
        const int e2 = r & 3, hb = (r >> 2) & 1, a = r >> 3;
        const int qi = 2 * hb + (a >> 1), head = 4 * (a & 1) + e2;
        const float* ap = p.iq + ((size_t)NPR + b * 4 + qi) * 512 + head * 64 + 8 * hh;
#pragma unroll
        for (int ks = 0; ks < 4; ++ks) af[ks] = ld_f32x8_bf16(ap + 16 * ks);
    }
    float wq[2][8];
#pragma unroll
    for (int ql = 0; ql < 2; ++ql) {
        const float* wp = p.iw + ((size_t)NPR + b * 4 + 2 * hh + ql) * 8;
        const f32x4 w0 = *(const f32x4*)wp, w1 = *(const f32x4*)(wp + 4);
#pragma unroll
        for (int e2 = 0; e2 < 4; ++e2) { wq[ql][e2] = w0[e2]; wq[ql][4 + e2] = w1[e2]; }
    }
    for (int kt = wave; kt < 65; kt += 8) {
        const int s = 32 * kt + r;
        const float* kp;
        if (s < PAST) { const int pg = p.page_table[b * 16 + (s >> 7)]; kp = p.cache_ik + ((size_t)pg * 128 + (s & 127)) * 64; }
        else kp = p.ik_sample + ((size_t)b * DS + ((s - PAST) & 3)) * 64;
        kp += 8 * hh;
        f32x16 acc;
#pragma unroll
        for (int i = 0; i < 16; ++i) acc[i] = 0.f;
        bf16x8 bq[4];
#pragma unroll
        for (int ks = 0; ks < 4; ++ks) bq[ks] = ld_f32x8_bf16(kp + 16 * ks);
#pragma unroll
        for (int ks = 0; ks < 4; ++ks) acc = MFMA32(af[ks], bq[ks], acc);
#pragma unroll
        for (int ql = 0; ql < 2; ++ql) {
            float v = 0.f;
#pragma unroll
            for (int a2 = 0; a2 < 2; ++a2)
#pragma unroll
                for (int e2 = 0; e2 < 4; ++e2) v += wq[ql][4 * a2 + e2] * fmaxf(acc[4 * (2 * ql + a2) + e2], 0.f);
            sc[(2 * hh + ql) * 2112 + s] = v;
        }
    }
    __syncthreads();
    if (wave < 4) select_emit<false, 33>(sc + wave * 2112, PAST + wave, lane, nullptr, p.sel + ((size_t)NPR + b * 4 + wave) * 256);
    __syncthreads();
}

__device__ __forceinline__ void indexer_prompt_unit(const Params& p, float* sc, int b, int g8, int tid) {
    const int lane = tid & 63, wave = tid >> 6;
    const int r = lane & 31, hh = lane >> 5;
    const int t0 = g8 * 8;
    if (t0 < 256) {
        const int qpos = t0 + wave;
        unsigned long long* maskcol = p.maskT + (size_t)b * 65 * LPAD + qpos;
        for (int j = lane; j < 65; j += 64) {
            const int lo = j * 64;
            unsigned long long m = 0ull;
            if (qpos >= lo + 63) m = ~0ull; else if (qpos >= lo) m = (1ull << (qpos - lo + 1)) - 1ull;
            maskcol[(size_t)j * LPAD] = m;
        }
        return;
    }
    bf16x8 af[2][4];
    {
        const int e2 = r & 3, hb = (r >> 2) & 1, a = r >> 3;
        const int qi = 2 * hb + (a >> 1), head = 4 * (a & 1) + e2;
#pragma unroll
        for (int rt = 0; rt < 2; ++rt) {
            const bf16_t* ap = p.iq_b + ((size_t)b * LP + t0 + 4 * rt + qi) * 512 + head * 64 + 8 * hh;
#pragma unroll
            for (int ks = 0; ks < 4; ++ks) af[rt][ks] = *(const bf16x8*)(ap + 16 * ks);
        }
    }
    float wq[2][2][8];
#pragma unroll
    for (int rt = 0; rt < 2; ++rt)
#pragma unroll
        for (int ql = 0; ql < 2; ++ql) {
            const float* wp = p.iw + ((size_t)b * LP + t0 + 4 * rt + 2 * hh + ql) * 8;
            const f32x4 w0 = *(const f32x4*)wp, w1 = *(const f32x4*)(wp + 4);
#pragma unroll
            for (int e2 = 0; e2 < 4; ++e2) { wq[rt][ql][e2] = w0[e2]; wq[rt][ql][4 + e2] = w1[e2]; }
        }
    const int nkt = (t0 + 7) / 32 + 1;
    const bf16_t* kbase = p.ik_b + ((size_t)b * LPAD + r) * 64 + 8 * hh;
    bf16x8 bq[4];
    if (wave < nkt) {
#pragma unroll
        for (int ks = 0; ks < 4; ++ks) bq[ks] = *(const bf16x8*)(kbase + (size_t)wave * 32 * 64 + 16 * ks);
    }
    for (int kt = wave; kt < nkt; kt += 8) {
        bf16x8 bn[4];
        const int ktn = (kt + 8 < nkt) ? (kt + 8) : kt;
#pragma unroll
        for (int ks = 0; ks < 4; ++ks) bn[ks] = *(const bf16x8*)(kbase + (size_t)ktn * 32 * 64 + 16 * ks);
#pragma unroll
        for (int rt = 0; rt < 2; ++rt) {
            f32x16 acc;
#pragma unroll
            for (int i = 0; i < 16; ++i) acc[i] = 0.f;
#pragma unroll
            for (int ks = 0; ks < 4; ++ks) acc = MFMA32(af[rt][ks], bq[ks], acc);
#pragma unroll
            for (int ql = 0; ql < 2; ++ql) {
                float s = 0.f;
#pragma unroll
                for (int a2 = 0; a2 < 2; ++a2)
#pragma unroll
                    for (int e2 = 0; e2 < 4; ++e2) s += wq[rt][ql][4 * a2 + e2] * fmaxf(acc[4 * (2 * ql + a2) + e2], 0.f);
                sc[(4 * rt + 2 * hh + ql) * 4160 + 32 * kt + r] = s;
            }
        }
#pragma unroll
        for (int ks = 0; ks < 4; ++ks) bq[ks] = bn[ks];
    }
    __syncthreads();
    {
        const int qpos = t0 + wave;
        if (t0 + 7 < 33 * 64) select_emit<true, 33>(sc + wave * 4160, qpos, lane, p.maskT + (size_t)b * 65 * LPAD + qpos, nullptr);
        else select_emit<true, 65>(sc + wave * 4160, qpos, lane, p.maskT + (size_t)b * 65 * LPAD + qpos, nullptr);
    }
    __syncthreads();
}

__device__ __forceinline__ void indexer_phase(const Params& p, char* smem, int bid, int nb, int rep = 0) {
    int* slot = (int*)(smem + LDS_BYTES - 32);
    for (;;) {
        const int tid = tid_opaque();
        unsigned zofs = 0; asm volatile("" : "+v"(zofs));
        float* sc = (float*)(smem + zofs);
        if (threadIdx.x == 0) *slot = (int)atomicAdd(p.bar + 3648 + 16 * rep, 1u);
        __syncthreads();
        const int u = *slot;
        __syncthreads();
        if (u >= DB + BATCH * 514) break;
        if (u < DB) {
            indexer_sample_unit(p, sc, u, tid);
        } else {
            const int v = u - DB;
            indexer_prompt_unit(p, sc, v & 3, 513 - (v >> 2), tid);
        }
    }
}

__device__ __forceinline__ void attn_sample_query(const Params& p, char* smem, int row) {
    float* qs = (float*)smem;
    float* ps = qs + 1024;
    const float** kptr = (const float**)(ps + 2048);
    const float** vptr = kptr + 256;
    float* red = (float*)(vptr + 256);
    const int tid = tid_opaque(), lane = tid & 63, wave = tid >> 6;
    const int b = (row - NPR) >> 2;
    qs[tid] = p.qr[(size_t)row * 1024 + tid];
    qs[tid + 512] = p.qr[(size_t)row * 1024 + 512 + tid];
    if (tid < 256) {
        const int s = p.sel[(size_t)row * 256 + tid];
        const float *kp, *vp;
        if (s < PAST) { const int pg = p.page_table[b * 16 + ((s < 0 ? 0 : s) >> 7)]; const size_t ro = ((size_t)pg * 128 + ((s < 0 ? 0 : s) & 127)) * 256; kp = p.cache_k + ro; vp = p.cache_v + ro; }
        else { const size_t ro = ((size_t)b * DS + (s - PAST)) * 256; kp = p.k_sample + ro; vp = p.v_sample + ro; }
        kptr[tid] = (s < 0) ? nullptr : kp;
        vptr[tid] = vp;
    }
    __syncthreads();
    {
        const int j = tid & 255, kvh = tid >> 8;
        const float* kp0 = kptr[j];
        const bool valid = kp0 != nullptr;
        const float* kp = (valid ? kp0 : vptr[j]) + kvh * 128;
        float d0 = 0.f, d1 = 0.f, d2 = 0.f, d3 = 0.f;
        const float* q0 = qs + (kvh * 4) * 128;
#pragma unroll 16
        for (int c = 0; c < 32; ++c) {
            const f32x4 kv = *(const f32x4*)(kp + c * 4);
            const f32x4 a0 = *(const f32x4*)(q0 + c * 4), a1 = *(const f32x4*)(q0 + 128 + c * 4), a2 = *(const f32x4*)(q0 + 256 + c * 4),
                        a3 = *(const f32x4*)(q0 + 384 + c * 4);
            d0 += kv[0] * a0[0] + kv[1] * a0[1] + kv[2] * a0[2] + kv[3] * a0[3];
            d1 += kv[0] * a1[0] + kv[1] * a1[1] + kv[2] * a1[2] + kv[3] * a1[3];
            d2 += kv[0] * a2[0] + kv[1] * a2[1] + kv[2] * a2[2] + kv[3] * a2[3];
            d3 += kv[0] * a3[0] + kv[1] * a3[1] + kv[2] * a3[2] + kv[3] * a3[3];
        }
        const float scl = 0.08838834764831845f;
        ps[(kvh * 4 + 0) * 256 + j] = valid ? d0 * scl : -INFINITY;
        ps[(kvh * 4 + 1) * 256 + j] = valid ? d1 * scl : -INFINITY;
        ps[(kvh * 4 + 2) * 256 + j] = valid ? d2 * scl : -INFINITY;
        ps[(kvh * 4 + 3) * 256 + j] = valid ? d3 * scl : -INFINITY;
    }
    __syncthreads();
    {
        float v[4]; float m = -INFINITY;
#pragma unroll
        for (int i = 0; i < 4; ++i) { v[i] = ps[wave * 256 + lane + 64 * i]; m = fmaxf(m, v[i]); }
        m = wave_max(m);
        float sum = 0.f;
#pragma unroll
        for (int i = 0; i < 4; ++i) { v[i] = __expf(v[i] - m); sum += v[i]; }
        sum = wave_sum(sum);
        const float inv = 1.f / sum;
#pragma unroll
        for (int i = 0; i < 4; ++i) ps[wave * 256 + lane + 64 * i] = v[i] * inv;
    }
    __syncthreads();
    {
        const int kvh = tid >> 8, kg = (tid >> 5) & 7, d4 = tid & 31;
        f32x4 acc[4];
#pragma unroll
        for (int g = 0; g < 4; ++g) acc[g] = (f32x4){0.f, 0.f, 0.f, 0.f};
#pragma unroll 16
        for (int i = 0; i < 32; ++i) {
            const int j = kg * 32 + i;
            const f32x4 vv = *(const f32x4*)(vptr[j] + kvh * 128 + d4 * 4);
#pragma unroll
            for (int g = 0; g < 4; ++g) acc[g] += vv * ps[(kvh * 4 + g) * 256 + j];
        }
#pragma unroll
        for (int g = 0; g < 4; ++g) *(f32x4*)(red + ((kg * 2 + kvh) * 4 + g) * 128 + d4 * 4) = acc[g];
    }
    __syncthreads();
    {
        const int h = wave, d = lane * 2;
        float o0 = 0.f, o1 = 0.f;
#pragma unroll
        for (int kg = 0; kg < 8; ++kg) { const f32x2 t = *(const f32x2*)(red + ((kg * 2 + (h >> 2)) * 4 + (h & 3)) * 128 + d); o0 += t[0]; o1 += t[1]; }
        *(unsigned*)(p.gated + (size_t)row * 1024 + h * 128 + d) = pk2(o0, o1);
    }
    __syncthreads();
}

constexpr int AT_K = 0, AT_V = 64 * 136, AT_ELEMS = 64 * 136 + 128 * 72;
__device__ __forceinline__ void attn_dense_unit(const Params& p, char* smem, int b, int kvh, int qb) {
    bf16_t* lds = (bf16_t*)smem;
    const int tid = tid_opaque(), lane = tid & 63, wave = tid >> 6;
    const int r = lane & 31, hh = lane >> 5;
    const int g = wave & 3, qs = wave >> 2;
    const int head = kvh * 4 + g;
    const int tq = 64 * qb + 32 * qs + r;
    const int tqc = (tq < LP) ? tq : (LP - 1);
    bf16x8 qf[8];
    {
        const bf16_t* qp = p.q_b + ((size_t)b * LP + tqc) * 1024 + head * 128 + 8 * hh;
#pragma unroll
        for (int ks = 0; ks < 8; ++ks) qf[ks] = *(const bf16x8*)(qp + 16 * ks);
    }
    f32x16 O[4];
#pragma unroll
    for (int i = 0; i < 4; ++i)
#pragma unroll
        for (int j = 0; j < 16; ++j) O[i][j] = 0.f;
    float mrun = -3.0e38f, lrun = 0.f;
    const bf16_t* Kg = p.k_b + ((size_t)(b * 2 + kvh) * LPAD) * 128;
    const bf16_t* Vg = p.vt_b + ((size_t)(b * 2 + kvh) * 128) * LPAD;
    const unsigned long long* mcol = p.maskT + (size_t)b * 65 * LPAD + tq;
    const int kc0 = tid, kc1 = tid + 512;
    uint4 sk0, sk1, sv0, sv1;
#define AT_GLOAD(kt_) do { const bf16_t* kg_ = Kg + (size_t)(kt_) * 64 * 128; const bf16_t* vg_ = Vg + (size_t)(kt_) * 64; \
        sk0 = *(const uint4*)(kg_ + (size_t)kc0 * 8); sk1 = *(const uint4*)(kg_ + (size_t)kc1 * 8); \
        sv0 = *(const uint4*)(vg_ + (size_t)(kc0 >> 3) * LPAD + (kc0 & 7) * 8); sv1 = *(const uint4*)(vg_ + (size_t)(kc1 >> 3) * LPAD + (kc1 & 7) * 8); } while (0)
#define AT_SSTORE(buf_) do { bf16_t* q_ = (buf_); \
        *(uint4*)(q_ + AT_K + (kc0 >> 4) * 136 + (kc0 & 15) * 8) = sk0; *(uint4*)(q_ + AT_K + (kc1 >> 4) * 136 + (kc1 & 15) * 8) = sk1; \
        *(uint4*)(q_ + AT_V + (kc0 >> 3) * 72 + (kc0 & 7) * 8) = sv0; *(uint4*)(q_ + AT_V + (kc1 >> 3) * 72 + (kc1 & 7) * 8) = sv1; } while (0)
    AT_GLOAD(0); AT_SSTORE(lds);
    __syncthreads();
    for (int kt = 0; kt <= qb; ++kt) {
        unsigned zofs = 0; asm volatile("" : "+v"(zofs));
        bf16_t* cur = lds + (kt & 1) * AT_ELEMS + zofs;
        bf16_t* nxt = lds + ((kt + 1) & 1) * AT_ELEMS + zofs;
        const bool more = kt < qb;
        if (more) { AT_GLOAD(kt + 1); }
        const unsigned long long mw = mcol[(size_t)kt * LPAD];
        f32x16 st[2];
#pragma unroll
        for (int j = 0; j < 16; ++j) { st[0][j] = 0.f; st[1][j] = 0.f; }
#pragma unroll
        for (int ks = 0; ks < 8; ++ks) {
            st[0] = MFMA32(*(const bf16x8*)(cur + AT_K + (r) * 136 + 16 * ks + 8 * hh), qf[ks], st[0]);
            st[1] = MFMA32(*(const bf16x8*)(cur + AT_K + (32 + r) * 136 + 16 * ks + 8 * hh), qf[ks], st[1]);
        }
        float mx = -3.0e38f;
#pragma unroll
        for (int kk = 0; kk < 2; ++kk) {
            const unsigned w = (unsigned)(mw >> (32 * kk)) >> (4 * hh);
#pragma unroll
            for (int reg = 0; reg < 16; ++reg) {
                const int bit = (reg & 3) + 8 * (reg >> 2);
                const float v = ((w >> bit) & 1u) ? st[kk][reg] : -3.0e38f;
                st[kk][reg] = v;
                mx = fmaxf(mx, v);
            }
        }
        mx = fmaxf(mx, __shfl_xor(mx, 32));
        const float mnew = fmaxf(mrun, mx);
        const float alpha = __builtin_amdgcn_exp2f(mrun - mnew);
        mrun = mnew;
        float psum = 0.f;
#pragma unroll
        for (int kk = 0; kk < 2; ++kk)
#pragma unroll
            for (int reg = 0; reg < 16; ++reg) { const float pv = __builtin_amdgcn_exp2f(st[kk][reg] - mnew); st[kk][reg] = pv; psum += pv; }
        lrun = lrun * alpha + psum;
#pragma unroll
        for (int dt = 0; dt < 4; ++dt) O[dt] = O[dt] * alpha;
        bf16x8 pb[2][2];
#pragma unroll
        for (int kk = 0; kk < 2; ++kk)
#pragma unroll
            for (int s = 0; s < 2; ++s) pb[kk][s] = pack_step(st[kk], s);
#pragma unroll
        for (int dt = 0; dt < 4; ++dt)
#pragma unroll
            for (int kk = 0; kk < 2; ++kk)
#pragma unroll
                for (int s = 0; s < 2; ++s)
                    O[dt] = MFMA32(frag_perm(cur + AT_V + (32 * dt + r) * 72 + 32 * kk + 16 * s + 4 * hh), pb[kk][s], O[dt]);
        if (more) { AT_SSTORE(nxt); }
        __syncthreads();
    }
    const float ltot = lrun + __shfl_xor(lrun, 32);
    const float inv = 1.f / ltot;
    if (tq < LP) {
        bf16_t* op = p.gated + ((size_t)b * LP + tq) * 1024 + head * 128;
#pragma unroll
        for (int dt = 0; dt < 4; ++dt)
#pragma unroll
            for (int g4 = 0; g4 < 4; ++g4) {
                f32x4 v;
#pragma unroll
                for (int e2 = 0; e2 < 4; ++e2) v[e2] = O[dt][4 * g4 + e2] * inv;
                st_bf16x4(op + 32 * dt + 8 * g4 + 4 * hh, v);
            }
    }
    __syncthreads();
}

__device__ __forceinline__ void attn_phase(const Params& p, char* smem, int bid, int nb, int rep = 0) {
    int* slot = (int*)(smem + LDS_BYTES - 32);
    for (;;) {
        if (threadIdx.x == 0) *slot = (int)atomicAdd(p.bar + 3584 + 16 * rep, 1u);
        __syncthreads();
        const int u = *slot;
        __syncthreads();
        if (u >= 520 + NSR) break;
        if (u < 520) attn_dense_unit(p, smem, (u & 7) >> 1, u & 1, 64 - (u >> 3));
        else attn_sample_query(p, smem, NPR + (u - 520));
    }
}

#define XB_TMO      128
#define XB_XCNT(j)  (256  + 64 * (j))
#define XB_XSUB(j)  (1280 + 64 * (j))
#define XB_XGEN(j)  (2304 + 64 * (j))
#define XB_TOP      3328
#define XB_TOPGEN   3392
#define XCD_BAR_WORDS 3456
#define XB_SPIN_CAP (1u << 18)
#define LAS __attribute__((address_space(3)))

__device__ __forceinline__ unsigned xb_ld(unsigned* p)              { return __hip_atomic_load(p, __ATOMIC_RELAXED, __HIP_MEMORY_SCOPE_AGENT); }
__device__ __forceinline__ unsigned xb_add(unsigned* p, unsigned v) { return __hip_atomic_fetch_add(p, v, __ATOMIC_RELAXED, __HIP_MEMORY_SCOPE_AGENT); }
__device__ __forceinline__ unsigned xb_xcc_id() { return (unsigned)__builtin_amdgcn_s_getreg((3 << 11) | 20) & 0xFu; }
#define XB_SPIN(cond, bar) do { unsigned _sp = 0; while (cond) { __builtin_amdgcn_s_sleep(1); \
    if ((++_sp & 255u) == 0u) { if (xb_ld(&(bar)[XB_TMO])) break; if (_sp > XB_SPIN_CAP) { atomicAdd(&(bar)[XB_TMO], 1u); break; } } } } while (0)

struct XcdBarrier {
    unsigned* bar; unsigned x;
    volatile LAS unsigned* st;
};

__device__ __forceinline__ XcdBarrier xcd_barrier_post(unsigned* bar, volatile LAS unsigned* st) {
    XcdBarrier b; b.bar = bar; b.x = xb_xcc_id(); b.st = st;
    if (threadIdx.x == 0) (void)xb_add(&bar[XB_XCNT(b.x)], 1u);
    return b;
}
__device__ __forceinline__ void xcd_barrier_complete(unsigned* bar, unsigned x, unsigned& nloc, unsigned& nx) {
    const unsigned G = gridDim.x * gridDim.y * gridDim.z;
    unsigned sum, cnt, mine, sp = 0u;
    for (;;) {
        sum = 0u; cnt = 0u; mine = 0u;
#pragma unroll
        for (unsigned j = 0; j < 16; ++j) { const unsigned c = xb_ld(&bar[XB_XCNT(j)]); sum += c; cnt += (c > 0u) ? 1u : 0u; mine = (j == x) ? c : mine; }
        if (sum == G) break;
        __builtin_amdgcn_s_sleep(1);
        if ((++sp & 255u) == 0u) { if (xb_ld(&bar[XB_TMO])) break; if (sp > XB_SPIN_CAP) { atomicAdd(&bar[XB_TMO], 1u); break; } }
    }
    nloc = mine > 0u ? mine : 1u; nx = cnt > 0u ? cnt : 1u;
}

__device__ __forceinline__ void xcd_barrier(const XcdBarrier& b) {
    asm volatile("s_waitcnt vmcnt(0)" ::: "memory");
    __syncthreads();
    if (threadIdx.x == 0) {
        unsigned* bar = b.bar;
        __builtin_amdgcn_s_waitcnt(0);
        unsigned nloc = b.st[0], nx = b.st[1];
        if (nloc == 0u) { xcd_barrier_complete(bar, b.x, nloc, nx); b.st[0] = nloc; b.st[1] = nx; }
        const unsigned old = xb_add(&bar[XB_XSUB(b.x)], 1u);
        const unsigned gen = old / nloc;
        if (old + 1u == (gen + 1u) * nloc) {
            __builtin_amdgcn_fence(__ATOMIC_RELEASE, "agent");
            asm volatile("s_waitcnt vmcnt(0)" ::: "memory");
            const unsigned og = xb_add(&bar[XB_TOP], 1u);
            const unsigned tg = og / nx;
            if (og + 1u == (tg + 1u) * nx) xb_add(&bar[XB_TOPGEN], 1u);
            else XB_SPIN(xb_ld(&bar[XB_TOPGEN]) == tg, bar);
            __builtin_amdgcn_fence(__ATOMIC_ACQUIRE, "agent");
            xb_add(&bar[XB_XGEN(b.x)], 1u);
            asm volatile("s_waitcnt vmcnt(0)" ::: "memory");
        } else {
            XB_SPIN(xb_ld(&bar[XB_XGEN(b.x)]) == gen, bar);
            __builtin_amdgcn_fence(__ATOMIC_ACQUIRE, "agent");
            asm volatile("s_waitcnt vmcnt(0)" ::: "memory");
        }
    }
    __syncthreads();
}


constexpr int NPHASE = 19;
template <int PH>
__device__ __forceinline__ void run_phase(const Params& p, char* smem, int bid, int nb, int rep = 0) {
    constexpr int MT = MPAD / 256;
    if constexpr (PH == 0) phase_prologue(p, smem, bid, nb);
    else if constexpr (PH == 1) gemm_big(p.hA, D, p.wt_gin, GIN_PAD, EpiGdnIn{p.mixed, p.z, p.ba}, smem, bid, nb);
    else if constexpr (PH == 2) gdn_stageA(p, smem, bid, nb);
    else if constexpr (PH == 3) gdn_seq_phase(p, smem, bid, nb, rep);
    else if constexpr (PH == 4) gdn_gate_phase(p, bid, nb);
    else if constexpr (PH == 5) gemm_n1024(p.gated, 2048, p.wt_gout, EpiResid{p.preln, p.hA}, EpiSlab{p.slab}, 8, smem, bid, nb);
    else if constexpr (PH == 6) ln_phase(p.preln, p.ln1_g, p.ln1_b, p.hB, nullptr, nullptr, p.slab, 8, p.hA, bid, nb);
    else if constexpr (PH == 7) gemm_big(p.hB, D, p.wt_w1, DFF, EpiRelu2{p.act}, smem, bid, nb);
    else if constexpr (PH == 8) gemm_n1024(p.act, DFF, p.wt_w2, EpiResid{p.preln, p.hB}, EpiSlab{p.slab}, 16, smem, bid, nb);
    else if constexpr (PH == 9) ln_phase(p.preln, p.ln2_g, p.ln2_b, p.hA, nullptr, nullptr, p.slab, 16, p.hB, bid, nb);
    else if constexpr (PH == 10) gemm_big(p.hA, D, p.wt_din, DIN_PAD, EpiF32{p.p1, DIN_PAD}, smem, bid, nb);
    else if constexpr (PH == 11) dsa_post_phase(p, smem, bid, nb);
    else if constexpr (PH == 12) indexer_phase(p, smem, bid, nb, rep);
    else if constexpr (PH == 13) attn_phase(p, smem, bid, nb, rep);
    else if constexpr (PH == 14) gemm_n1024(p.gated, D, p.wt_do, EpiResid{p.preln, p.hA}, EpiSlab{p.slab}, 4, smem, bid, nb);
    else if constexpr (PH == 15) ln_phase(p.preln, p.ln1_g + D, p.ln1_b + D, p.hB, nullptr, nullptr, p.slab, 4, p.hA, bid, nb);
    else if constexpr (PH == 16) gemm_big(p.hB, D, p.wt_w1 + (size_t)D * DFF, DFF, EpiRelu2{p.act}, smem, bid, nb);
    else if constexpr (PH == 17) gemm_n1024(p.act, DFF, p.wt_w2 + (size_t)D * DFF, EpiResid{p.preln, p.hB}, EpiSlab{p.slab}, 16, smem, bid, nb);
    else if constexpr (PH == 18) ln_phase(p.preln, p.ln2_g + D, p.ln2_b + D, nullptr, p.y_prompt, p.y_sample, p.slab, 16, p.hB, bid, nb);
}

template <int PH>
__global__ void __launch_bounds__(NTHR, 2) k_phase(Params p) {
    extern __shared__ __attribute__((aligned(16))) char smem[];
    run_phase<PH>(p, smem, blockIdx.x, gridDim.x);
}

template <int PH>
__device__ __forceinline__ void mega_run(const Params& p, char* smem, const XcdBarrier& bar) {
    run_phase<PH>(p, smem, blockIdx.x, gridDim.x);
#ifdef PROBE_MASK
    if constexpr ((PROBE_MASK >> PH) & 1) { xcd_barrier(bar); run_phase<PH>(p, smem, blockIdx.x, gridDim.x, 1); }
#endif
    if constexpr (PH + 1 < NPHASE) {
        xcd_barrier(bar);
        mega_run<PH + 1>(p, smem, bar);
    }
}
__global__ void __launch_bounds__(NTHR, 2) k_mega(Params p) {
    extern __shared__ __attribute__((aligned(16))) char smem[];
    volatile LAS unsigned* st = (volatile LAS unsigned*)(smem + LDS_BYTES - 16);
    if (threadIdx.x == 0) { st[0] = 0u; st[1] = 0u; st[2] = 0u; st[3] = 0u; }
    __syncthreads();
    XcdBarrier bar = xcd_barrier_post(p.bar, st);
    mega_run<0>(p, smem, bar);
}

template <int PH>
void launch_phase(const Params& p, hipStream_t stream) {
    static bool attr_done = false;
    if (!attr_done) {
        (void)hipFuncSetAttribute((const void*)k_phase<PH>, hipFuncAttributeMaxDynamicSharedMemorySize, LDS_BYTES);
        attr_done = true;
    }
    hipLaunchKernelGGL(k_phase<PH>, dim3(256), dim3(NTHR), LDS_BYTES, stream, p);
}
template <int PH>
void launch_all(const Params& p, hipStream_t stream) {
    launch_phase<PH>(p, stream);
    if constexpr (PH + 1 < NPHASE) launch_all<PH + 1>(p, stream);
}

}

extern "C" void kernel_launch(void* const* d_in, const int* in_sizes, int n_in, void* d_out, int out_size, void* d_ws, size_t ws_size,
                              hipStream_t stream) {
    Params p{};
    p.x_prompt = (const float*)d_in[0]; p.x_sample = (const float*)d_in[1]; p.state_gdn = (const float*)d_in[2];
    p.state_conv = (const float*)d_in[3]; p.cache_k = (const float*)d_in[4]; p.cache_v = (const float*)d_in[5];
    p.cache_ik = (const float*)d_in[6]; p.page_table = (const int*)d_in[7]; p.meta = (const float*)d_in[8];
    p.ln1_g = (const float*)d_in[9]; p.ln1_b = (const float*)d_in[10]; p.ln2_g = (const float*)d_in[11]; p.ln2_b = (const float*)d_in[12];
    p.mlp_w1 = (const float*)d_in[13]; p.mlp_w2 = (const float*)d_in[14]; p.gdn_w_in = (const float*)d_in[15];
    p.gdn_conv_w = (const float*)d_in[16]; p.gdn_a_log = (const float*)d_in[17]; p.gdn_dt_bias = (const float*)d_in[18];
    p.gdn_norm_w = (const float*)d_in[19]; p.gdn_w_out = (const float*)d_in[20]; p.dsa_w_in = (const float*)d_in[21];
    p.dsa_ik_g = (const float*)d_in[22]; p.dsa_ik_b = (const float*)d_in[23]; p.dsa_w_o = (const float*)d_in[24];
    float* o = (float*)d_out;
    p.y_prompt = o; o += (size_t)BATCH * SEQ * D;
    p.y_sample = o; o += (size_t)NSR * D;
    p.gs_prompt = o; o += (size_t)BATCH * 16 * 128 * 128;
    p.gc_prompt = o; o += (size_t)BATCH * 3 * 4096;
    p.gs_sample = o; o += (size_t)DB * 16 * 128 * 128;
    p.gc_sample = o; o += (size_t)DB * 3 * 4096;
    p.k_prompt = o; o += (size_t)NPR * 256;
    p.v_prompt = o; o += (size_t)NPR * 256;
    p.ik_prompt = o; o += (size_t)NPR * 64;
    p.k_sample = o; o += (size_t)NSR * 256;
    p.v_sample = o; o += (size_t)NSR * 256;
    p.ik_sample = o; o += (size_t)NSR * 64;
    char* w = (char*)d_ws;
    auto take = [&](size_t bytes) { char* r = w; w += (bytes + 255) & ~(size_t)255; return r; };
    p.bar = (unsigned*)take(16384);
    p.wt_gin = (bf16_t*)take((size_t)GIN_PAD * D * 2);
    p.wt_gout = (bf16_t*)take((size_t)D * 2048 * 2);
    p.wt_w1 = (bf16_t*)take((size_t)2 * D * DFF * 2);
    p.wt_w2 = (bf16_t*)take((size_t)2 * D * DFF * 2);
    p.wt_din = (bf16_t*)take((size_t)DIN_PAD * D * 2);
    p.wt_do = (bf16_t*)take((size_t)D * D * 2);
    p.hA = (bf16_t*)take((size_t)MPAD * D * 2);
    p.hB = (bf16_t*)take((size_t)MPAD * D * 2);
    p.preln = (float*)take((size_t)MPAD * D * 4);
    p.mixed = (bf16_t*)take((size_t)MPAD * 4096 * 2);
    p.z = (bf16_t*)take((size_t)MPAD * 2048 * 2);
    p.ba = (float*)take((size_t)MPAD * 32 * 4);
    p.gated = (bf16_t*)take((size_t)MPAD * 2048 * 2);
    p.act = (bf16_t*)take((size_t)MPAD * DFF * 2);
    p.p1 = (float*)take((size_t)MPAD * DIN_PAD * 4);
    p.qr = (float*)take((size_t)MPAD * 1024 * 4);
    p.iq = (float*)take((size_t)MPAD * 512 * 4);
    p.iw = (float*)take((size_t)MPAD * 8 * 4);
    p.sel = (int*)take((size_t)MPAD * 256 * 4);
    p.g_o = (bf16_t*)take((size_t)NPR * 2048 * 2);
    p.rope_tab = (float*)take((size_t)LP * 24 * 2 * 4);
    p.slab = (float*)take((size_t)16 * 768 * 1024 * 4);
    p.q_b = (bf16_t*)take((size_t)NPR * 1024 * 2);
    p.k_b = (bf16_t*)take((size_t)BATCH * 2 * LPAD * 128 * 2);
    p.vt_b = (bf16_t*)take((size_t)BATCH * 2 * 128 * LPAD * 2);
    p.iq_b = (bf16_t*)take((size_t)NPR * 512 * 2);
    p.ik_b = (bf16_t*)take((size_t)BATCH * LPAD * 64 * 2);
    p.maskT = (unsigned long long*)take((size_t)BATCH * 65 * LPAD * 8);
    p.g_dec = (float*)take((size_t)NCU * 4);
    p.g_u = (float*)p.act;
    p.g_negw = (bf16_t*)p.p1;
    p.g_qg = p.g_negw + (size_t)NCU * 8192;
    p.g_kdT = (bf16_t*)p.qr;
    p.g_aqk = (bf16_t*)p.iq;
    if ((size_t)(w - (char*)d_ws) > ws_size) { fprintf(stderr, "kernel_launch: workspace too small (%zu needed, %zu given)\n", (size_t)(w - (char*)d_ws), ws_size); return; }
#if MEGA
    static int grid = 0;
    if (grid == 0) {
        int dev = 0, cus = 0;
        if (hipGetDevice(&dev) != hipSuccess || hipDeviceGetAttribute(&cus, hipDeviceAttributeMultiprocessorCount, dev) != hipSuccess || cus <= 0) cus = 256;
        (void)hipFuncSetAttribute((const void*)k_mega, hipFuncAttributeMaxDynamicSharedMemorySize, LDS_BYTES);
        grid = cus;
    }
    (void)hipMemsetAsync(p.bar, 0, 16384, stream);
    hipLaunchKernelGGL(k_mega, dim3(grid), dim3(NTHR), LDS_BYTES, stream, p);
#else
    launch_all<0>(p, stream);
#endif
}
```

Before: 2.733 ms.

## Use LDS-only barriers, pack two GDN chunks per block, lazy softmax rescale

Replaces __syncthreads with a barrier that waits only on LDS counters (lgkmcnt) instead of draining all memory ops. GDN stage A now handles two chunk units per block, one 256-thread group each, and keeps V in bf16 LDS instead of a float RHS buffer. The indexer prefetches K tiles two iterations ahead, and dense attention prefetches the mask word. Dense attention also only rescales the running max when it grows by more than 8 and applies the mask with bit-select after exp2. These changes cut barrier and latency stalls, at the risk of hazards with outstanding global loads, more register pressure, and small numerical differences.

Measured after the change: 2.619 ms. 4.2% less time.

```diff
diff --git a/kernel.hip b/kernel.hip
--- a/kernel.hip
+++ b/kernel.hip
@@ -98,6 +98,7 @@
 }
 __device__ __forceinline__ float silu(float x) { return x * __builtin_amdgcn_rcpf(1.f + __expf(-x)); }
 __device__ __forceinline__ int tid_opaque() { int t = threadIdx.x; asm volatile("" : "+v"(t)); return t; }
+__device__ __forceinline__ void lds_barrier() { asm volatile("s_waitcnt lgkmcnt(0)\n\ts_barrier" ::: "memory"); }
 __device__ __forceinline__ void lds_fence() { asm volatile("s_waitcnt lgkmcnt(0)" ::: "memory"); }
 
 __device__ __forceinline__ void transpose_convert(const float* __restrict__ W, int K, int N, int Npad, bf16_t* __restrict__ WT, float* tile,
@@ -484,7 +485,7 @@
 #pragma unroll
         for (int o = 1; o < 32; o <<= 1) ssA += __shfl_xor(ssA, o);
         if ((lane & 31) == 0) pg[wq * 2 + half] = ssA;
-        __syncthreads();
+        lds_barrier();
         const float qn = rsqrtf((pg[0] + pg[2]) + (pg[4] + pg[6]) + 1e-6f) * 0.08838834764831845f;
         const float kn = rsqrtf((pg[1] + pg[3]) + (pg[5] + pg[7]) + 1e-6f);
         const float* bap = p.ba + (row0 + t) * 32;
@@ -516,7 +517,7 @@
 #pragma unroll
         for (int x = 1; x < 32; x <<= 1) s3 += __shfl_xor(s3, x);
         if (lane == 0) pg2[wq] = s3;
-        __syncthreads();
+        lds_barrier();
         if (half == 0) {
             const float rms = rsqrtf(((pg2[0] + pg2[1]) + (pg2[2] + pg2[3])) * (1.f / 128.f) + 1e-6f);
             const float zz = bf2f(p.z[(row0 + t) * 2048 + h * 128 + v]);
@@ -528,7 +529,7 @@
 #pragma unroll
         for (int k = 0; k < 64; ++k) So[(size_t)k * 128] = S[k];
     }
-    __syncthreads();
+    lds_barrier();
 }
 
 #define MFMA32(a, b, c) __builtin_amdgcn_mfma_f32_32x32x16_bf16((a), (b), (c), 0, 0, 0)
@@ -547,78 +548,76 @@
     return __builtin_bit_cast(bf16x8, q);
 }
 
+constexpr int SA_KB = 64 * 136 * 2, SA_VB = 2 * SA_KB, SA_AM = 3 * SA_KB, SA_SM = SA_AM + 64 * 68 * 4, SA_GROUP_BYTES = SA_SM + 5 * 64 * 4;
 __device__ __forceinline__ void gdn_stageA(const Params& p, char* smem0, int bid, int nb) {
-    const int tid = tid_opaque(), lane = tid & 63, wave = tid >> 6;
-    for (int idx = bid * NTHR + tid; idx < (BATCH + DB) * 3 * 4096; idx += nb * NTHR) {
-        const int c = idx & 4095, r = (idx >> 12) % 3, b = idx / (3 * 4096);
-        if (b < BATCH) p.gc_prompt[idx] = bf2f(p.mixed[((size_t)b * LP + (LP - 3) + r) * 4096 + c]);
-        else { const int bs = b - BATCH; p.gc_sample[(size_t)(bs * 3 + r) * 4096 + c] = bf2f(p.mixed[((size_t)NPR + bs * 4 + 1 + r) * 4096 + c]); }
-    }
-    for (int u = bid; u < NCU; u += nb) {
+    {
+        const int tid = tid_opaque();
+        for (int idx = bid * NTHR + tid; idx < (BATCH + DB) * 3 * 4096; idx += nb * NTHR) {
+            const int c = idx & 4095, r = (idx >> 12) % 3, b = idx / (3 * 4096);
+            if (b < BATCH) p.gc_prompt[idx] = bf2f(p.mixed[((size_t)b * LP + (LP - 3) + r) * 4096 + c]);
+            else { const int bs = b - BATCH; p.gc_sample[(size_t)(bs * 3 + r) * 4096 + c] = bf2f(p.mixed[((size_t)NPR + bs * 4 + 1 + r) * 4096 + c]); }
+        }
+    }
+    for (int base = bid * 2; base < NCU; base += nb * 2) {
+        const int tid = tid_opaque(), lane = tid & 63, grp = tid >> 8, wg = (tid >> 6) & 3, t2 = tid & 255;
         unsigned zofs = 0; asm volatile("" : "+v"(zofs));
-        char* smem = smem0 + zofs;
+        char* smem = smem0 + zofs + grp * SA_GROUP_BYTES;
         bf16_t* Qb = (bf16_t*)smem;
-        bf16_t* Kb = Qb + 64 * 136;
-        float* RHS = (float*)(Kb + 64 * 136);
-        float* Am = RHS + 64 * 256;
-        float* sbeta = Am + 64 * 68;
+        bf16_t* Kb = (bf16_t*)(smem + SA_KB);
+        bf16_t* Vb = (bf16_t*)(smem + SA_VB);
+        float* Am = (float*)(smem + SA_AM);
+        float* sbeta = (float*)(smem + SA_SM);
         float* sgc = sbeta + 64;
         float* segc = sgc + 64;
         float* sekd = segc + 64;
         float* srk = sekd + 64;
+        const int u = base + grp;
         const int h = u & 15, n = (u >> 4) % NCH, b = u / (16 * NCH);
         const int kh = h >> 1;
         const size_t su = (size_t)((b * 16 + h) * NCH + n);
         const int t0 = n * 64;
-        if (wave < 6) {
-            const int part = wave >> 1, half = wave & 1;
-            const int cq = lane & 31, tsub = lane >> 5;
-            const int tl0 = 32 * half + 16 * tsub;
-            const int chb = ((part == 0) ? (kh * 128) : (part == 1) ? (1024 + kh * 128) : (2048 + h * 128)) + cq * 4;
-            f32x4 cw[4];
-#pragma unroll
-            for (int j = 0; j < 4; ++j) cw[j] = *(const f32x4*)(p.gdn_conv_w + j * 4096 + chb);
-            uint2 xr[19];
-#pragma unroll
-            for (int i = 0; i < 19; ++i) {
-                const int t = t0 + tl0 - 3 + i;
-                if (t >= 0 && t < LP) xr[i] = *(const uint2*)(p.mixed + ((size_t)b * LP + t) * 4096 + chb);
-                else xr[i] = make_uint2(0u, 0u);
-            }
-#pragma unroll
-            for (int hb = 0; hb < 2; ++hb) {
+        {
+            const int cq = lane & 31, tsel = lane >> 5;
+            const int tl0 = 16 * wg + 8 * tsel;
+#pragma unroll
+            for (int part = 0; part < 3; ++part) {
+                const int chb = ((part == 0) ? (kh * 128) : (part == 1) ? (1024 + kh * 128) : (2048 + h * 128)) + cq * 4;
+                f32x4 cw[4];
+#pragma unroll
+                for (int j = 0; j < 4; ++j) cw[j] = *(const f32x4*)(p.gdn_conv_w + j * 4096 + chb);
+                uint2 xr[11];
+#pragma unroll
+                for (int i = 0; i < 11; ++i) {
+                    const int t = t0 + tl0 - 3 + i;
+                    if (t >= 0 && t < LP) xr[i] = *(const uint2*)(p.mixed + ((size_t)b * LP + t) * 4096 + chb);
+                    else xr[i] = make_uint2(0u, 0u);
+                }
                 f32x4 yv[8];
                 float ssv[8];
 #pragma unroll
-                for (int i8 = 0; i8 < 8; ++i8) {
-                    const int i = hb * 8 + i8;
+                for (int i = 0; i < 8; ++i) {
                     const f32x4 a = cvt_bf16x4(xr[i]) * cw[0] + cvt_bf16x4(xr[i + 1]) * cw[1] + cvt_bf16x4(xr[i + 2]) * cw[2] + cvt_bf16x4(xr[i + 3]) * cw[3];
                     const bool valid = (t0 + tl0 + i) < LP;
 #pragma unroll
-                    for (int e2 = 0; e2 < 4; ++e2) yv[i8][e2] = valid ? silu(a[e2]) : 0.f;
-                    ssv[i8] = (yv[i8][0] * yv[i8][0] + yv[i8][1] * yv[i8][1]) + (yv[i8][2] * yv[i8][2] + yv[i8][3] * yv[i8][3]);
+                    for (int e2 = 0; e2 < 4; ++e2) yv[i][e2] = valid ? silu(a[e2]) : 0.f;
+                    ssv[i] = (yv[i][0] * yv[i][0] + yv[i][1] * yv[i][1]) + (yv[i][2] * yv[i][2] + yv[i][3] * yv[i][3]);
                 }
                 if (part < 2) {
 #pragma unroll
                     for (int o = 1; o < 32; o <<= 1)
 #pragma unroll
-                        for (int i8 = 0; i8 < 8; ++i8) ssv[i8] += __shfl_xor(ssv[i8], o);
+                        for (int i = 0; i < 8; ++i) ssv[i] += __shfl_xor(ssv[i], o);
                 }
-#pragma unroll
-                for (int i8 = 0; i8 < 8; ++i8) {
-                    const int c = tl0 + hb * 8 + i8;
-                    f32x4 y = yv[i8];
-                    if (part < 2) {
-                        const float nrm = rsqrtf(ssv[i8] + 1e-6f) * ((part == 0) ? 0.08838834764831845f : 1.f);
-                        y = y * nrm;
-                        if (part == 0) st_bf16x4(Qb + c * 136 + cq * 4, y);
-                        else { st_bf16x4(Kb + c * 136 + cq * 4, y); *(f32x4*)(RHS + c * 256 + 128 + cq * 4) = y; }
-                    } else {
-                        *(f32x4*)(RHS + c * 256 + cq * 4) = y;
-                    }
+                bf16_t* dst = (part == 0) ? Qb : (part == 1) ? Kb : Vb;
+#pragma unroll
+                for (int i = 0; i < 8; ++i) {
+                    f32x4 y = yv[i];
+                    if (part < 2) y = y * (rsqrtf(ssv[i] + 1e-6f) * ((part == 0) ? 0.08838834764831845f : 1.f));
+                    st_bf16x4(dst + (tl0 + i) * 136 + cq * 4, y);
                 }
             }
-        } else if (wave == 6) {
+        }
+        if (wg == 0) {
             const int c = lane, t = t0 + c;
             float beta = 0.f, g = 0.f;
             if (t < LP) {
@@ -635,49 +634,76 @@
             sbeta[c] = beta; sgc[c] = gc; segc[c] = __expf(gc); sekd[c] = __expf(glast - gc); srk[c] = beta * __expf(gc);
             if (lane == 0) p.g_dec[su] = __expf(glast);
         }
-        __syncthreads();
+        lds_barrier();
         {
-            const int which = wave >> 2, ti = (wave >> 1) & 1, tj = wave & 1;
+            const int ti = wg >> 1, tj = wg & 1;
             const int r = lane & 31, hh = lane >> 5;
-            f32x16 acc;
-#pragma unroll
-            for (int i = 0; i < 16; ++i) acc[i] = 0.f;
-            const bf16_t* Ap = Kb + (32 * ti + r) * 136 + 8 * hh;
-            const bf16_t* Bp = (which ? Qb : Kb) + (32 * tj + r) * 136 + 8 * hh;
-#pragma unroll
-            for (int ks = 0; ks < 8; ++ks) acc = MFMA32(*(const bf16x8*)(Ap + 16 * ks), *(const bf16x8*)(Bp + 16 * ks), acc);
             const int c = 32 * tj + r;
             const float gcc = sgc[c], bc = sbeta[c];
-            if (which == 0) {
-#pragma unroll
-                for (int reg = 0; reg < 16; ++reg) {
-                    const int cp = 32 * ti + crow(reg, hh);
-                    const float dcy = __expf(fminf(gcc - sgc[cp], 0.f));
-                    Am[c * 68 + cp] = (cp < c) ? (bc * acc[reg] * dcy) : 0.f;
+#pragma unroll
+            for (int which = 0; which < 2; ++which) {
+                f32x16 acc;
+#pragma unroll
+                for (int i = 0; i < 16; ++i) acc[i] = 0.f;
+                const bf16_t* Ap = Kb + (32 * ti + r) * 136 + 8 * hh;
+                const bf16_t* Bp = (which ? Qb : Kb) + (32 * tj + r) * 136 + 8 * hh;
+#pragma unroll
+                for (int ks = 0; ks < 8; ++ks) acc = MFMA32(*(const bf16x8*)(Ap + 16 * ks), *(const bf16x8*)(Bp + 16 * ks), acc);
+                if (which == 0) {
+#pragma unroll
+                    for (int reg = 0; reg < 16; ++reg) {
+                        const int cp = 32 * ti + crow(reg, hh);
+                        const float dcy = __expf(fminf(gcc - sgc[cp], 0.f));
+                        Am[c * 68 + cp] = (cp < c) ? (bc * acc[reg] * dcy) : 0.f;
+                    }
+                } else {
+                    bf16_t* aq = p.g_aqk + su * 4096 + (size_t)c * 64;
+#pragma unroll
+                    for (int g4 = 0; g4 < 4; ++g4) {
+                        const int cp0 = 32 * ti + 8 * g4 + 4 * hh;
+                        f32x4 v;
+#pragma unroll
+                        for (int e2 = 0; e2 < 4; ++e2) {
+                            const int cp = cp0 + e2;
+                            const float dcy = __expf(fminf(gcc - sgc[cp], 0.f));
+                            v[e2] = (cp <= c) ? (acc[4 * g4 + e2] * dcy) : 0.f;
+                        }
+                        st_bf16x4(aq + cp0, v);
+                    }
                 }
-            } else {
-                bf16_t* aq = p.g_aqk + su * 4096 + (size_t)c * 64;
-#pragma unroll
-                for (int g4 = 0; g4 < 4; ++g4) {
-                    const int cp0 = 32 * ti + 8 * g4 + 4 * hh;
-                    f32x4 v;
-#pragma unroll
-                    for (int e2 = 0; e2 < 4; ++e2) {
-                        const int cp = cp0 + e2;
-                        const float dcy = __expf(fminf(gcc - sgc[cp], 0.f));
-                        v[e2] = (cp <= c) ? (acc[4 * g4 + e2] * dcy) : 0.f;
-                    }
-                    st_bf16x4(aq + cp0, v);
-                }
-            }
-        }
-        __syncthreads();
-        if (wave < 4) {
-            const int col = 64 * wave + lane;
-            const float* rs = sbeta + __builtin_amdgcn_readfirstlane((wave < 2) ? 0 : 256);
+            }
+        }
+        {
+#pragma unroll
+            for (int it = 0; it < 4; ++it) {
+                const int chk = t2 + 256 * it, c = chk >> 4, d0 = (chk & 15) * 8;
+                const float ee = segc[c];
+                const uint4 raw = *(const uint4*)(Qb + c * 136 + d0);
+                uint4 o;
+                o.x = pk2(__uint_as_float(raw.x << 16) * ee, __uint_as_float(raw.x & 0xffff0000u) * ee);
+                o.y = pk2(__uint_as_float(raw.y << 16) * ee, __uint_as_float(raw.y & 0xffff0000u) * ee);
+                o.z = pk2(__uint_as_float(raw.z << 16) * ee, __uint_as_float(raw.z & 0xffff0000u) * ee);
+                o.w = pk2(__uint_as_float(raw.w << 16) * ee, __uint_as_float(raw.w & 0xffff0000u) * ee);
+                *(uint4*)(p.g_qg + su * 8192 + c * 128 + d0) = o;
+            }
+#pragma unroll
+            for (int it = 0; it < 4; ++it) {
+                const int item = t2 + 256 * it, d = item & 127, c0 = (item >> 7) * 8;
+                float v[8];
+#pragma unroll
+                for (int i = 0; i < 8; ++i) v[i] = bf2f(Kb[(c0 + i) * 136 + d]) * sekd[c0 + i];
+                uint4 o; o.x = pk2(v[0], v[1]); o.y = pk2(v[2], v[3]); o.z = pk2(v[4], v[5]); o.w = pk2(v[6], v[7]);
+                *(uint4*)(p.g_kdT + su * 8192 + d * 64 + c0) = o;
+            }
+        }
+        lds_barrier();
+        {
+            const int col = 64 * wg + lane;
+            const float* rs = sbeta + __builtin_amdgcn_readfirstlane((wg < 2) ? 0 : 256);
+            const bf16_t* src = ((wg < 2) ? Vb : Kb) + (col & 127);
             float x[64];
 #pragma unroll
-            for (int i = 0; i < 64; ++i) x[i] = RHS[i * 256 + col] * rs[i];
+            for (int i = 0; i < 64; ++i) x[i] = bf2f(src[i * 136]) * rs[i];
 #pragma unroll
             for (int i0 = 0; i0 < 64; i0 += 4) {
                 float a0 = x[i0], a1 = x[i0 + 1], a2 = x[i0 + 2], a3 = x[i0 + 3];
@@ -691,14 +717,14 @@
                     a0 -= r0[3] * x[j4 + 3]; a1 -= r1[3] * x[j4 + 3]; a2 -= r2[3] * x[j4 + 3]; a3 -= r3[3] * x[j4 + 3];
                     if ((j4 & 12) == 12) asm volatile("" ::: "memory");
                 }
-                const f32x4 t1 = *(const f32x4*)(Am + (i0 + 1) * 68 + i0), t2 = *(const f32x4*)(Am + (i0 + 2) * 68 + i0), t3 = *(const f32x4*)(Am + (i0 + 3) * 68 + i0);
+                const f32x4 t1 = *(const f32x4*)(Am + (i0 + 1) * 68 + i0), t2v = *(const f32x4*)(Am + (i0 + 2) * 68 + i0), t3 = *(const f32x4*)(Am + (i0 + 3) * 68 + i0);
                 a1 -= t1[0] * a0;
-                a2 -= t2[0] * a0; a2 -= t2[1] * a1;
+                a2 -= t2v[0] * a0; a2 -= t2v[1] * a1;
                 a3 -= t3[0] * a0; a3 -= t3[1] * a1; a3 -= t3[2] * a2;
                 x[i0] = a0; x[i0 + 1] = a1; x[i0 + 2] = a2; x[i0 + 3] = a3;
                 asm volatile("" ::: "memory");
             }
-            if (wave < 2) {
+            if (wg < 2) {
                 float* up = p.g_u + su * 8192 + col;
 #pragma unroll
                 for (int i = 0; i < 64; ++i) up[i * 128] = x[i];
@@ -707,31 +733,8 @@
 #pragma unroll
                 for (int i = 0; i < 64; ++i) wp[i * 128] = f2bf(-x[i]);
             }
-        } else {
-            const int t2 = tid - 256;
-#pragma unroll
-            for (int it = 0; it < 4; ++it) {
-                const int chk = t2 + 256 * it, c = chk >> 4, d0 = (chk & 15) * 8;
-                const float e = segc[c];
-                const uint4 raw = *(const uint4*)(Qb + c * 136 + d0);
-                uint4 o;
-                o.x = pk2(__uint_as_float(raw.x << 16) * e, __uint_as_float(raw.x & 0xffff0000u) * e);
-                o.y = pk2(__uint_as_float(raw.y << 16) * e, __uint_as_float(raw.y & 0xffff0000u) * e);
-                o.z = pk2(__uint_as_float(raw.z << 16) * e, __uint_as_float(raw.z & 0xffff0000u) * e);
-                o.w = pk2(__uint_as_float(raw.w << 16) * e, __uint_as_float(raw.w & 0xffff0000u) * e);
-                *(uint4*)(p.g_qg + su * 8192 + c * 128 + d0) = o;
-            }
-#pragma unroll
-            for (int it = 0; it < 4; ++it) {
-                const int item = t2 + 256 * it, d = item & 127, c0 = (item >> 7) * 8;
-                float v[8];
-#pragma unroll
-                for (int i = 0; i < 8; ++i) v[i] = bf2f(Kb[(c0 + i) * 136 + d]) * sekd[c0 + i];
-                uint4 o; o.x = pk2(v[0], v[1]); o.y = pk2(v[2], v[3]); o.z = pk2(v[4], v[5]); o.w = pk2(v[6], v[7]);
-                *(uint4*)(p.g_kdT + su * 8192 + d * 64 + c0) = o;
-            }
-        }
-        __syncthreads();
+        }
+        lds_barrier();
     }
 }
 
@@ -772,20 +775,20 @@
         bf16_t* buf1 = lds + GB_ELEMS;
         GB_GLOAD(sa, 0); GB_SSTORE(sa, buf0);
         GB_GLOAD(sa, 1);
-        __syncthreads();
+        lds_barrier();
         for (int n = 0; n < NCH; n += 2) {
             if (n + 2 < NCH) { GB_GLOAD(sb, n + 2); }
             if (n + 1 < NCH) { GB_SSTORE(sa, buf1); }
-            __syncthreads();
+            lds_barrier();
             if (n + 1 >= NCH) break;
             if (n + 3 < NCH) { GB_GLOAD(sa, n + 3); }
             if (n + 2 < NCH) { GB_SSTORE(sb, buf0); }
-            __syncthreads();
+            lds_barrier();
         }
     } else {
         GB_ULOAD(0);
         float dec_next = p.g_dec[su0];
-        __syncthreads();
+        lds_barrier();
         for (int n = 0; n < NCH; ++n) {
             unsigned zofs = 0; asm volatile("" : "+v"(zofs));
             bf16_t* cur = lds + (n & 1) * GB_ELEMS + zofs;
@@ -829,6 +832,7 @@
                     for (int s = 0; s < 2; ++s)
                         S[dt] = MFMA32(frag_perm(cur + GB_KD + (32 * dt + r) * 72 + 32 * ckt + 16 * s + 4 * hh), vb[ckt][s], S[dt]);
             }
+            asm volatile("" :: "v"(un0), "v"(un1), "v"(dec_next));
 #pragma unroll
             for (int ct = 0; ct < 2; ++ct)
 #pragma unroll
@@ -836,7 +840,7 @@
                     const int t = 64 * n + 32 * ct + crow(reg, hh);
                     if (t < LP) p.g_o[(((size_t)b * LP + t) * 16 + h) * 128 + 32 * wave + r] = f2bf(o[ct][reg]);
                 }
-            __syncthreads();
+            lds_barrier();
         }
     }
     if (!loader) {
@@ -846,7 +850,7 @@
             for (int reg = 0; reg < 16; ++reg)
                 p.gs_prompt[((size_t)(b * 16 + h) * 128 + 32 * dt + crow(reg, hh)) * 128 + 32 * wave + r] = S[dt][reg];
     }
-    __syncthreads();
+    lds_barrier();
 }
 
 __device__ __forceinline__ void gdn_seq_phase(const Params& p, char* smem, int bid, int nb, int rep = 0) {
@@ -855,9 +859,9 @@
     const int tid = tid_opaque();
     for (;;) {
         if (threadIdx.x == 0) *slot = (int)atomicAdd(p.bar + 3520 + 16 * rep, 1u);
-        __syncthreads();
+        lds_barrier();
         const int u = *slot;
-        __syncthreads();
+        lds_barrier();
         if (u >= DB * 16 / 2) break;
         gdn_sample_pass(p, smem, u, tid_opaque());
     }
@@ -971,7 +975,7 @@
             }
             if (lane < 8) p.iw[(size_t)row * 8 + lane] = P[2112 + lane] * 0.35355339059327373f;
         }
-        __syncthreads();
+        lds_barrier();
         if (prompt) {
 #pragma unroll
             for (int i = 0; i < 4; ++i) {
@@ -980,7 +984,7 @@
                 *(uint4*)(p.vt_b + ((size_t)(b * 2 + (rr >> 7)) * 128 + (rr & 127)) * LPAD + t0 + c8) = v;
             }
         }
-        __syncthreads();
+        lds_barrier();
     }
     for (int idx = bid * NTHR + tid_opaque(); idx < BATCH * (LPAD - LP) * 256; idx += nb * NTHR) {
         const int c = idx & 255, tp = (idx >> 8) % (LPAD - LP), bb = idx / ((LPAD - LP) * 256);
@@ -1099,33 +1103,57 @@
 #pragma unroll
         for (int e2 = 0; e2 < 4; ++e2) { wq[ql][e2] = w0[e2]; wq[ql][4 + e2] = w1[e2]; }
     }
-    for (int kt = wave; kt < 65; kt += 8) {
-        const int s = 32 * kt + r;
+    asm volatile("" :: "v"(af[0]), "v"(af[1]), "v"(af[2]), "v"(af[3]));
+#pragma unroll
+    for (int ql = 0; ql < 2; ++ql) asm volatile("" :: "v"(wq[ql][0]), "v"(wq[ql][1]), "v"(wq[ql][2]), "v"(wq[ql][3]), "v"(wq[ql][4]), "v"(wq[ql][5]), "v"(wq[ql][6]), "v"(wq[ql][7]));
+    const float* kps[9];
+#pragma unroll
+    for (int i = 0; i < 9; ++i) {
+        const int kt = wave + 8 * i;
+        const int s = 32 * (kt < 65 ? kt : 64) + r;
         const float* kp;
         if (s < PAST) { const int pg = p.page_table[b * 16 + (s >> 7)]; kp = p.cache_ik + ((size_t)pg * 128 + (s & 127)) * 64; }
         else kp = p.ik_sample + ((size_t)b * DS + ((s - PAST) & 3)) * 64;
-        kp += 8 * hh;
-        f32x16 acc;
-#pragma unroll
-        for (int i = 0; i < 16; ++i) acc[i] = 0.f;
-        bf16x8 bq[4];
-#pragma unroll
-        for (int ks = 0; ks < 4; ++ks) bq[ks] = ld_f32x8_bf16(kp + 16 * ks);
-#pragma unroll
-        for (int ks = 0; ks < 4; ++ks) acc = MFMA32(af[ks], bq[ks], acc);
-#pragma unroll
-        for (int ql = 0; ql < 2; ++ql) {
-            float v = 0.f;
-#pragma unroll
-            for (int a2 = 0; a2 < 2; ++a2)
-#pragma unroll
-                for (int e2 = 0; e2 < 4; ++e2) v += wq[ql][4 * a2 + e2] * fmaxf(acc[4 * (2 * ql + a2) + e2], 0.f);
-            sc[(2 * hh + ql) * 2112 + s] = v;
-        }
-    }
-    __syncthreads();
+        kps[i] = kp + 8 * hh;
+    }
+    f32x4 nx[8];
+#pragma unroll
+    for (int ks = 0; ks < 4; ++ks) { nx[2 * ks] = *(const f32x4*)(kps[0] + 16 * ks); nx[2 * ks + 1] = *(const f32x4*)(kps[0] + 16 * ks + 4); }
+#pragma unroll
+    for (int i = 0; i < 9; ++i) {
+        const int kt = wave + 8 * i;
+        if (kt < 65) {
+            const int s = 32 * kt + r;
+            bf16x8 bq[4];
+#pragma unroll
+            for (int ks = 0; ks < 4; ++ks) {
+                u32x4 q; q[0] = pk2(nx[2 * ks][0], nx[2 * ks][1]); q[1] = pk2(nx[2 * ks][2], nx[2 * ks][3]);
+                q[2] = pk2(nx[2 * ks + 1][0], nx[2 * ks + 1][1]); q[3] = pk2(nx[2 * ks + 1][2], nx[2 * ks + 1][3]);
+                bq[ks] = __builtin_bit_cast(bf16x8, q);
+            }
+            if (i + 1 < 9) {
+#pragma unroll
+                for (int ks = 0; ks < 4; ++ks) { nx[2 * ks] = *(const f32x4*)(kps[i + 1] + 16 * ks); nx[2 * ks + 1] = *(const f32x4*)(kps[i + 1] + 16 * ks + 4); }
+            }
+            f32x16 acc;
+#pragma unroll
+            for (int j = 0; j < 16; ++j) acc[j] = 0.f;
+#pragma unroll
+            for (int ks = 0; ks < 4; ++ks) acc = MFMA32(af[ks], bq[ks], acc);
+#pragma unroll
+            for (int ql = 0; ql < 2; ++ql) {
+                float v = 0.f;
+#pragma unroll
+                for (int a2 = 0; a2 < 2; ++a2)
+#pragma unroll
+                    for (int e2 = 0; e2 < 4; ++e2) v += wq[ql][4 * a2 + e2] * fmaxf(acc[4 * (2 * ql + a2) + e2], 0.f);
+                sc[(2 * hh + ql) * 2112 + s] = v;
+            }
+        }
+    }
+    lds_barrier();
     if (wave < 4) select_emit<false, 33>(sc + wave * 2112, PAST + wave, lane, nullptr, p.sel + ((size_t)NPR + b * 4 + wave) * 256);
-    __syncthreads();
+    lds_barrier();
 }
 
 __device__ __forceinline__ void indexer_prompt_unit(const Params& p, float* sc, int b, int g8, int tid) {
@@ -1166,16 +1194,22 @@
         }
     const int nkt = (t0 + 7) / 32 + 1;
     const bf16_t* kbase = p.ik_b + ((size_t)b * LPAD + r) * 64 + 8 * hh;
-    bf16x8 bq[4];
-    if (wave < nkt) {
-#pragma unroll
-        for (int ks = 0; ks < 4; ++ks) bq[ks] = *(const bf16x8*)(kbase + (size_t)wave * 32 * 64 + 16 * ks);
-    }
+    bf16x8 bq[4], bn[4];
+    {
+        const int k1 = (wave + 8 < nkt) ? (wave + 8) : wave;
+#pragma unroll
+        for (int ks = 0; ks < 4; ++ks) { bq[ks] = *(const bf16x8*)(kbase + (size_t)wave * 32 * 64 + 16 * ks); bn[ks] = *(const bf16x8*)(kbase + (size_t)k1 * 32 * 64 + 16 * ks); }
+    }
+    asm volatile("" :: "v"(af[0][0]), "v"(af[0][1]), "v"(af[0][2]), "v"(af[0][3]), "v"(af[1][0]), "v"(af[1][1]), "v"(af[1][2]), "v"(af[1][3]));
+#pragma unroll
+    for (int rt = 0; rt < 2; ++rt)
+#pragma unroll
+        for (int ql = 0; ql < 2; ++ql) asm volatile("" :: "v"(wq[rt][ql][0]), "v"(wq[rt][ql][1]), "v"(wq[rt][ql][2]), "v"(wq[rt][ql][3]), "v"(wq[rt][ql][4]), "v"(wq[rt][ql][5]), "v"(wq[rt][ql][6]), "v"(wq[rt][ql][7]));
     for (int kt = wave; kt < nkt; kt += 8) {
-        bf16x8 bn[4];
-        const int ktn = (kt + 8 < nkt) ? (kt + 8) : kt;
-#pragma unroll
-        for (int ks = 0; ks < 4; ++ks) bn[ks] = *(const bf16x8*)(kbase + (size_t)ktn * 32 * 64 + 16 * ks);
+        bf16x8 bn2[4];
+        const int ktn = (kt + 16 < nkt) ? (kt + 16) : kt;
+#pragma unroll
+        for (int ks = 0; ks < 4; ++ks) bn2[ks] = *(const bf16x8*)(kbase + (size_t)ktn * 32 * 64 + 16 * ks);
 #pragma unroll
         for (int rt = 0; rt < 2; ++rt) {
             f32x16 acc;
@@ -1194,15 +1228,15 @@
             }
         }
 #pragma unroll
-        for (int ks = 0; ks < 4; ++ks) bq[ks] = bn[ks];
-    }
-    __syncthreads();
+        for (int ks = 0; ks < 4; ++ks) { bq[ks] = bn[ks]; bn[ks] = bn2[ks]; }
+    }
+    lds_barrier();
     {
         const int qpos = t0 + wave;
         if (t0 + 7 < 33 * 64) select_emit<true, 33>(sc + wave * 4160, qpos, lane, p.maskT + (size_t)b * 65 * LPAD + qpos, nullptr);
         else select_emit<true, 65>(sc + wave * 4160, qpos, lane, p.maskT + (size_t)b * 65 * LPAD + qpos, nullptr);
     }
-    __syncthreads();
+    lds_barrier();
 }
 
 __device__ __forceinline__ void indexer_phase(const Params& p, char* smem, int bid, int nb, int rep = 0) {
@@ -1212,9 +1246,9 @@
         unsigned zofs = 0; asm volatile("" : "+v"(zofs));
         float* sc = (float*)(smem + zofs);
         if (threadIdx.x == 0) *slot = (int)atomicAdd(p.bar + 3648 + 16 * rep, 1u);
-        __syncthreads();
+        lds_barrier();
         const int u = *slot;
-        __syncthreads();
+        lds_barrier();
         if (u >= DB + BATCH * 514) break;
         if (u < DB) {
             indexer_sample_unit(p, sc, u, tid);
@@ -1243,7 +1277,7 @@
         kptr[tid] = (s < 0) ? nullptr : kp;
         vptr[tid] = vp;
     }
-    __syncthreads();
+    lds_barrier();
     {
         const int j = tid & 255, kvh = tid >> 8;
         const float* kp0 = kptr[j];
@@ -1267,7 +1301,7 @@
         ps[(kvh * 4 + 2) * 256 + j] = valid ? d2 * scl : -INFINITY;
         ps[(kvh * 4 + 3) * 256 + j] = valid ? d3 * scl : -INFINITY;
     }
-    __syncthreads();
+    lds_barrier();
     {
         float v[4]; float m = -INFINITY;
 #pragma unroll
@@ -1281,7 +1315,7 @@
 #pragma unroll
         for (int i = 0; i < 4; ++i) ps[wave * 256 + lane + 64 * i] = v[i] * inv;
     }
-    __syncthreads();
+    lds_barrier();
     {
         const int kvh = tid >> 8, kg = (tid >> 5) & 7, d4 = tid & 31;
         f32x4 acc[4];
@@ -1297,7 +1331,7 @@
 #pragma unroll
         for (int g = 0; g < 4; ++g) *(f32x4*)(red + ((kg * 2 + kvh) * 4 + g) * 128 + d4 * 4) = acc[g];
     }
-    __syncthreads();
+    lds_barrier();
     {
         const int h = wave, d = lane * 2;
         float o0 = 0.f, o1 = 0.f;
@@ -1305,7 +1339,7 @@
         for (int kg = 0; kg < 8; ++kg) { const f32x2 t = *(const f32x2*)(red + ((kg * 2 + (h >> 2)) * 4 + (h & 3)) * 128 + d); o0 += t[0]; o1 += t[1]; }
         *(unsigned*)(p.gated + (size_t)row * 1024 + h * 128 + d) = pk2(o0, o1);
     }
-    __syncthreads();
+    lds_barrier();
 }
 
 constexpr int AT_K = 0, AT_V = 64 * 136, AT_ELEMS = 64 * 136 + 128 * 72;
@@ -1341,14 +1375,17 @@
         *(uint4*)(q_ + AT_K + (kc0 >> 4) * 136 + (kc0 & 15) * 8) = sk0; *(uint4*)(q_ + AT_K + (kc1 >> 4) * 136 + (kc1 & 15) * 8) = sk1; \
         *(uint4*)(q_ + AT_V + (kc0 >> 3) * 72 + (kc0 & 7) * 8) = sv0; *(uint4*)(q_ + AT_V + (kc1 >> 3) * 72 + (kc1 & 7) * 8) = sv1; } while (0)
     AT_GLOAD(0); AT_SSTORE(lds);
-    __syncthreads();
+    unsigned long long mw_next = mcol[0];
+    asm volatile("" :: "v"(qf[0]), "v"(qf[1]), "v"(qf[2]), "v"(qf[3]), "v"(qf[4]), "v"(qf[5]), "v"(qf[6]), "v"(qf[7]), "v"(mw_next));
+    lds_barrier();
     for (int kt = 0; kt <= qb; ++kt) {
         unsigned zofs = 0; asm volatile("" : "+v"(zofs));
         bf16_t* cur = lds + (kt & 1) * AT_ELEMS + zofs;
         bf16_t* nxt = lds + ((kt + 1) & 1) * AT_ELEMS + zofs;
         const bool more = kt < qb;
         if (more) { AT_GLOAD(kt + 1); }
-        const unsigned long long mw = mcol[(size_t)kt * LPAD];
+        const unsigned long long mw = mw_next;
+        if (more) mw_next = mcol[(size_t)(kt + 1) * LPAD];
         f32x16 st[2];
 #pragma unroll
         for (int j = 0; j < 16; ++j) { st[0][j] = 0.f; st[1][j] = 0.f; }
@@ -1357,30 +1394,31 @@
             st[0] = MFMA32(*(const bf16x8*)(cur + AT_K + (r) * 136 + 16 * ks + 8 * hh), qf[ks], st[0]);
             st[1] = MFMA32(*(const bf16x8*)(cur + AT_K + (32 + r) * 136 + 16 * ks + 8 * hh), qf[ks], st[1]);
         }
-        float mx = -3.0e38f;
+        float mx = fmaxf(st[0][0], st[1][0]);
+#pragma unroll
+        for (int reg = 1; reg < 16; reg += 1) mx = fmaxf(mx, fmaxf(st[0][reg], st[1][reg]));
+        mx = fmaxf(mx, __shfl_xor(mx, 32));
+        const float mnew = (mx > mrun + 8.f) ? mx : mrun;
+        if (__any(mnew != mrun)) {
+            const float alpha = __builtin_amdgcn_exp2f(mrun - mnew);
+            lrun *= alpha;
+#pragma unroll
+            for (int dt = 0; dt < 4; ++dt) O[dt] = O[dt] * alpha;
+            mrun = mnew;
+        }
+        float psum = 0.f;
 #pragma unroll
         for (int kk = 0; kk < 2; ++kk) {
-            const unsigned w = (unsigned)(mw >> (32 * kk)) >> (4 * hh);
+            const int w = (int)((unsigned)(mw >> (32 * kk)) >> (4 * hh));
 #pragma unroll
             for (int reg = 0; reg < 16; ++reg) {
                 const int bit = (reg & 3) + 8 * (reg >> 2);
-                const float v = ((w >> bit) & 1u) ? st[kk][reg] : -3.0e38f;
-                st[kk][reg] = v;
-                mx = fmaxf(mx, v);
-            }
-        }
-        mx = fmaxf(mx, __shfl_xor(mx, 32));
-        const float mnew = fmaxf(mrun, mx);
-        const float alpha = __builtin_amdgcn_exp2f(mrun - mnew);
-        mrun = mnew;
-        float psum = 0.f;
-#pragma unroll
-        for (int kk = 0; kk < 2; ++kk)
-#pragma unroll
-            for (int reg = 0; reg < 16; ++reg) { const float pv = __builtin_amdgcn_exp2f(st[kk][reg] - mnew); st[kk][reg] = pv; psum += pv; }
-        lrun = lrun * alpha + psum;
-#pragma unroll
-        for (int dt = 0; dt < 4; ++dt) O[dt] = O[dt] * alpha;
+                const int keep = __builtin_amdgcn_sbfe(w, bit, 1);
+                const float pv = __uint_as_float(__float_as_uint(__builtin_amdgcn_exp2f(st[kk][reg] - mrun)) & (unsigned)keep);
+                st[kk][reg] = pv; psum += pv;
+            }
+        }
+        lrun += psum;
         bf16x8 pb[2][2];
 #pragma unroll
         for (int kk = 0; kk < 2; ++kk)
@@ -1394,7 +1432,7 @@
                 for (int s = 0; s < 2; ++s)
                     O[dt] = MFMA32(frag_perm(cur + AT_V + (32 * dt + r) * 72 + 32 * kk + 16 * s + 4 * hh), pb[kk][s], O[dt]);
         if (more) { AT_SSTORE(nxt); }
-        __syncthreads();
+        lds_barrier();
     }
     const float ltot = lrun + __shfl_xor(lrun, 32);
     const float inv = 1.f / ltot;
@@ -1410,16 +1448,16 @@
                 st_bf16x4(op + 32 * dt + 8 * g4 + 4 * hh, v);
             }
     }
-    __syncthreads();
+    lds_barrier();
 }
 
 __device__ __forceinline__ void attn_phase(const Params& p, char* smem, int bid, int nb, int rep = 0) {
     int* slot = (int*)(smem + LDS_BYTES - 32);
     for (;;) {
         if (threadIdx.x == 0) *slot = (int)atomicAdd(p.bar + 3584 + 16 * rep, 1u);
-        __syncthreads();
+        lds_barrier();
         const int u = *slot;
-        __syncthreads();
+        lds_barrier();
         if (u >= 520 + NSR) break;
         if (u < 520) attn_dense_unit(p, smem, (u & 7) >> 1, u & 1, 64 - (u >> 3));
         else attn_sample_query(p, smem, NPR + (u - 520));
```
